# Kernel tuning notes

Measured on AMD Instinct MI355X. Metric: run time of the kernel, lower is better.

The kernel has to match this reference:

```python
"""Hybrid chunk-causal streaming-encoder trunk: DEPTH layers, each with parallel head groups.

Per layer:
  h   = RMSNorm(x)
  P   = h @ W_in    (one combined input projection; columns split among the head groups)
  A   = multi-head latent attention with low-rank q / kv compression, a decoupled rotary key,
        per-head QK RMS-norm and a block-causal chunk mask, swept over 128-query blocks
  Bm  = chunked attention: each 64-frame chunk attends to itself and the previous 8 chunks
        (a gathered 9-chunk key band), per-head QK RMS-norm and a learned
        clipped-relative-distance bias per head
  x  += concat(GroupRMSNorm(A), GroupRMSNorm(Bm)) @ W_out
  x  += W_down( silu(g) * u ),  [g|u] = causal depthwise conv3( RMSNorm(x) @ W_up )

Inputs:  x (BATCH, SEQ, D_MODEL) float32, positions (BATCH, SEQ) int32, per-layer weights stacked on a leading DEPTH axis.
Output:  (BATCH, SEQ, D_MODEL).
"""
import jax, jax.numpy as jnp
from jax import lax

D_MODEL = 1024
BATCH = 8
SEQ = 4096
DEPTH = 4

CHUNK = 64
Q_BLOCK = 128
EPS = 1e-6
NEG_INF = -1e30

MLA_HEADS = 8
MLA_NOPE = 64
MLA_ROPE = 32
MLA_QK = MLA_NOPE + MLA_ROPE
MLA_V = 64
Q_LORA = 256
KV_LORA = 128
ROPE_BASE = 10000.0
MLA_WIDTH = MLA_HEADS * MLA_V

CA_HEADS = 8
CA_HEAD_DIM = 64
CA_WIDTH = CA_HEADS * CA_HEAD_DIM
LEFT_CHUNKS = 8
BAND_CHUNKS = LEFT_CHUNKS + 1
BAND = BAND_CHUNKS * CHUNK
REL_CLIP = 128
N_REL = 2 * REL_CLIP + 1

D_MIX = MLA_WIDTH + CA_WIDTH
OFF_CQ = 0
OFF_CKV = OFF_CQ + Q_LORA
OFF_KR = OFF_CKV + KV_LORA
OFF_CA = OFF_KR + MLA_ROPE
IN_COLS = OFF_CA + 3 * CA_WIDTH

D_FF = 2816
CONV_W = 3


def rmsnorm(x, g):
    xf = x.astype(jnp.float32)
    y = xf * lax.rsqrt(jnp.mean(xf * xf, axis=-1, keepdims=True) + EPS)
    return (y * g.astype(jnp.float32)).astype(x.dtype)


def rope_tables(positions):
    inv = ROPE_BASE ** (-jnp.arange(0, MLA_ROPE, 2, dtype=jnp.float32) / MLA_ROPE)
    ang = positions.astype(jnp.float32)[..., None] * inv
    return jnp.cos(ang), jnp.sin(ang)


def apply_rope(t, cos, sin):
    t1, t2 = jnp.split(t.astype(jnp.float32), 2, axis=-1)
    c = cos[:, :, None, :]
    s = sin[:, :, None, :]
    return jnp.concatenate([t1 * c - t2 * s, t1 * s + t2 * c], axis=-1).astype(t.dtype)


def rope_tail(t, cos, sin):
    return jnp.concatenate([t[..., :MLA_NOPE], apply_rope(t[..., MLA_NOPE:], cos, sin)], axis=-1)


def mla_mixer(c_q, c_kv, k_rope, cos, sin, w_uq, w_ukv, g_qa, g_kva, g_qn, g_kn):
    B, S, _ = c_q.shape
    q = (rmsnorm(c_q, g_qa) @ w_uq).reshape(B, S, MLA_HEADS, MLA_QK)
    kv = (rmsnorm(c_kv, g_kva) @ w_ukv).reshape(B, S, MLA_HEADS, MLA_NOPE + MLA_V)
    k_nope, v = kv[..., :MLA_NOPE], kv[..., MLA_NOPE:]
    k_r = jnp.broadcast_to(k_rope[:, :, None, :], (B, S, MLA_HEADS, MLA_ROPE))
    k = jnp.concatenate([k_nope, k_r], axis=-1)
    q = rope_tail(rmsnorm(q, g_qn), cos, sin)
    k = rope_tail(rmsnorm(k, g_kn), cos, sin)
    scale = MLA_QK ** -0.5
    n_qb = S // Q_BLOCK
    q_blocks = q.reshape(B, n_qb, Q_BLOCK, MLA_HEADS, MLA_QK).transpose(1, 0, 2, 3, 4)
    k_chunk = jnp.arange(S) // CHUNK

    def one_block(args):
        qb, bidx = args
        q_chunk = (bidx * Q_BLOCK + jnp.arange(Q_BLOCK)) // CHUNK
        s = jnp.einsum('bqhd,bkhd->bhqk', qb, k).astype(jnp.float32) * scale
        mask = k_chunk[None, :] <= q_chunk[:, None]
        s = jnp.where(mask[None, None], s, NEG_INF)
        p = jax.nn.softmax(s, axis=-1).astype(v.dtype)
        return jnp.einsum('bhqk,bkhd->bqhd', p, v)

    out = lax.map(one_block, (q_blocks, jnp.arange(n_qb)))
    return out.transpose(1, 0, 2, 3, 4).reshape(B, S, MLA_WIDTH)


def chunk_rel_mixer(qkv, rel_bias, g_qn, g_kn):
    B, S, _ = qkv.shape
    nc = S // CHUNK
    qkv = qkv.reshape(B, S, 3, CA_HEADS, CA_HEAD_DIM)
    q = rmsnorm(qkv[:, :, 0], g_qn)
    k = rmsnorm(qkv[:, :, 1], g_kn)
    v = qkv[:, :, 2]
    qc = q.reshape(B, nc, CHUNK, CA_HEADS, CA_HEAD_DIM)

    def band(t):
        tc = t.reshape(B, nc, CHUNK, CA_HEADS, CA_HEAD_DIM)
        tp = jnp.pad(tc, ((0, 0), (LEFT_CHUNKS, 0), (0, 0), (0, 0), (0, 0)))
        return jnp.concatenate([tp[:, j:j + nc] for j in range(BAND_CHUNKS)], axis=2)

    kb, vb = band(k), band(v)
    scale = CA_HEAD_DIM ** -0.5
    s = jnp.einsum('bcqhd,bckhd->bhcqk', qc, kb).astype(jnp.float32) * scale
    qi = jnp.arange(CHUNK)
    kj = jnp.arange(BAND)
    dist = qi[:, None] + LEFT_CHUNKS * CHUNK - kj[None, :]
    idx = jnp.clip(dist, -REL_CLIP, REL_CLIP) + REL_CLIP
    bias = rel_bias[:, idx].astype(jnp.float32)
    valid = (jnp.arange(nc)[:, None] - LEFT_CHUNKS + kj[None, :] // CHUNK) >= 0
    s = jnp.where(valid[None, None, :, None, :], s + bias[None, :, None], NEG_INF)
    p = jax.nn.softmax(s, axis=-1).astype(vb.dtype)
    o = jnp.einsum('bhcqk,bckhd->bcqhd', p, vb)
    return o.reshape(B, S, CA_WIDTH)


def conv_glu_ffn(h, w_up, conv_w, conv_b, w_down):
    S = h.shape[1]
    u = h @ w_up
    up = jnp.pad(u, ((0, 0), (CONV_W - 1, 0), (0, 0)))
    u = sum(up[:, i:i + S] * conv_w[i] for i in range(CONV_W)) + conv_b
    g, val = u[..., :D_FF], u[..., D_FF:]
    return (jax.nn.silu(g) * val) @ w_down


def setup_inputs(seed: int = 0) -> dict:
    key = jax.random.key(seed)
    ks = jax.random.split(key, 24)
    f32 = jnp.float32

    def nrm(k, shape, scale):
        return jax.random.normal(k, shape, f32) * scale

    def gain(k, shape):
        return 1.0 + 0.02 * jax.random.normal(k, shape, f32)

    x = jax.random.normal(ks[0], (BATCH, SEQ, D_MODEL), f32)
    positions = jnp.broadcast_to(jnp.arange(SEQ, dtype=jnp.int32)[None, :], (BATCH, SEQ))
    return {
        "x": x,
        "positions": positions,
        "g_mix": gain(ks[1], (DEPTH, D_MODEL)),
        "w_in": nrm(ks[2], (DEPTH, D_MODEL, IN_COLS), D_MODEL ** -0.5),
        "w_uq": nrm(ks[3], (DEPTH, Q_LORA, MLA_HEADS * MLA_QK), Q_LORA ** -0.5),
        "w_ukv": nrm(ks[4], (DEPTH, KV_LORA, MLA_HEADS * (MLA_NOPE + MLA_V)), KV_LORA ** -0.5),
        "g_q_lora": gain(ks[5], (DEPTH, Q_LORA)),
        "g_kv_lora": gain(ks[6], (DEPTH, KV_LORA)),
        "g_mla_q": gain(ks[7], (DEPTH, MLA_QK)),
        "g_mla_k": gain(ks[8], (DEPTH, MLA_QK)),
        "g_ca_q": gain(ks[9], (DEPTH, CA_HEAD_DIM)),
        "g_ca_k": gain(ks[10], (DEPTH, CA_HEAD_DIM)),
        "rel_bias": nrm(ks[11], (DEPTH, CA_HEADS, N_REL), 0.2),
        "g_out_mla": gain(ks[12], (DEPTH, MLA_WIDTH)),
        "g_out_ca": gain(ks[13], (DEPTH, CA_WIDTH)),
        "w_out": nrm(ks[14], (DEPTH, D_MIX, D_MODEL), D_MIX ** -0.5),
        "g_ffn": gain(ks[15], (DEPTH, D_MODEL)),
        "w_up": nrm(ks[16], (DEPTH, D_MODEL, 2 * D_FF), D_MODEL ** -0.5),
        "conv_w": nrm(ks[17], (DEPTH, CONV_W, 2 * D_FF), CONV_W ** -0.5),
        "conv_b": nrm(ks[18], (DEPTH, 2 * D_FF), 0.02),
        "w_down": nrm(ks[19], (DEPTH, D_FF, D_MODEL), D_FF ** -0.5),
    }


def reference(x, positions, g_mix, w_in, w_uq, w_ukv, g_q_lora, g_kv_lora, g_mla_q, g_mla_k,
              g_ca_q, g_ca_k, rel_bias, g_out_mla, g_out_ca, w_out, g_ffn, w_up, conv_w,
              conv_b, w_down):
    cos, sin = rope_tables(positions)
    for l in range(DEPTH):
        h = rmsnorm(x, g_mix[l])
        proj = h @ w_in[l]
        c_q = proj[..., OFF_CQ:OFF_CKV]
        c_kv = proj[..., OFF_CKV:OFF_KR]
        k_rope = proj[..., OFF_KR:OFF_CA]
        qkv_b = proj[..., OFF_CA:]
        o_a = mla_mixer(c_q, c_kv, k_rope, cos, sin, w_uq[l], w_ukv[l], g_q_lora[l],
                        g_kv_lora[l], g_mla_q[l], g_mla_k[l])
        o_b = chunk_rel_mixer(qkv_b, rel_bias[l], g_ca_q[l], g_ca_k[l])
        o = jnp.concatenate([rmsnorm(o_a, g_out_mla[l]), rmsnorm(o_b, g_out_ca[l])], axis=-1)
        x = x + o @ w_out[l]
        x = x + conv_glu_ffn(rmsnorm(x, g_ffn[l]), w_up[l], conv_w[l], conv_b[l], w_down[l])
    return x
```

## Files before the change

kernel.hip:

```cpp
#include <hip/hip_runtime.h>
#include <hip/hip_cooperative_groups.h>
#include <cstdio>
#include <cstdint>
namespace cg = cooperative_groups;

#define LAS __attribute__((address_space(3)))
typedef unsigned short bf16_t;
typedef short bf16x8 __attribute__((ext_vector_type(8)));
typedef short s16x4 __attribute__((ext_vector_type(4)));
typedef float f32x4 __attribute__((ext_vector_type(4)));
typedef float f32x16 __attribute__((ext_vector_type(16)));
typedef unsigned u32x4 __attribute__((ext_vector_type(4)));
typedef unsigned u32x2 __attribute__((ext_vector_type(2)));

constexpr int T = 32768, S = 4096, NB = 8, DM = 1024, DEPTH = 4;
constexpr int INC = 1952, PW = 2048;
constexpr int DFF = 2816;
constexpr float EPS = 1e-6f;
constexpr int OFF_CKV = 256, OFF_KR = 384, OFF_CA = 512;
constexpr int NTHR = 512, NWAVES = 8;

constexpr size_t MiB = 1u << 20;
constexpr size_t W_LAYER = (size_t)(4 * MiB + MiB / 2 + MiB / 4 + 2 * MiB + 11 * MiB + 5 * MiB + MiB / 2);
constexpr size_t WO_IN = 0, WO_UQ = 4 * MiB, WO_UKV = WO_UQ + MiB / 2, WO_OUT = WO_UKV + MiB / 4, WO_UP = WO_OUT + 2 * MiB, WO_DOWN = WO_UP + 11 * MiB;
constexpr size_t WS_W = 1 * MiB;
constexpr size_t WS_HB = 96 * MiB;
constexpr size_t WS_PB = 160 * MiB;
constexpr size_t WS_QRAW = 288 * MiB;
constexpr size_t WS_KVRAW = 352 * MiB;
constexpr size_t WS_KM = 416 * MiB;
constexpr size_t WS_ACT = 160 * MiB;
constexpr size_t WS_HB2 = 352 * MiB;
constexpr size_t WS_SSQ = 95 * MiB;
constexpr size_t WS_GSS = 464 * MiB;
constexpr size_t WS_U4 = 336 * MiB;
constexpr size_t WS_RKV = 466 * MiB;
constexpr size_t WS_END = 467 * MiB;
static_assert(WS_W + 4 * W_LAYER <= WS_HB, "weights fit");
static_assert(WS_ACT + (size_t)T * DFF * 2 <= WS_KVRAW, "act overlay");

constexpr int RING_BYTES = 131072;
constexpr int XCH_OFF = RING_BYTES;
constexpr int LDS_BYTES = 147456;
constexpr int MISC_OFF = RING_BYTES + 8192;
constexpr int CW_BAR = 4096;
constexpr size_t CTL_ZERO_BYTES = 65536;

__device__ __forceinline__ unsigned f2bf(float f) { unsigned u = __builtin_bit_cast(unsigned, f); return (u + 0x7fffu + ((u >> 16) & 1u)) >> 16; }
__device__ __forceinline__ unsigned pk2(float lo, float hi) { unsigned r; asm volatile("v_cvt_pk_bf16_f32 %0, %1, %2" : "=v"(r) : "v"(lo), "v"(hi)); return r; }
__device__ __forceinline__ float bflo(unsigned u) { return __builtin_bit_cast(float, u << 16); }
__device__ __forceinline__ float bfhi(unsigned u) { return __builtin_bit_cast(float, u & 0xffff0000u); }

__device__ __forceinline__ float sx(float v, int o, int lane) { return __builtin_bit_cast(float, __builtin_amdgcn_ds_bpermute((lane ^ o) << 2, __builtin_bit_cast(int, v))); }

__device__ __forceinline__ float sum4(const float* p) { const f32x4 v = *(const f32x4*)p; return ((v.x + v.y) + v.z) + v.w; }

namespace pg8 {
constexpr int BM = 256, BK = 64, HALF = 128, HTB = HALF * BK * 2, STAGE_BYTES = 8 * HTB, NXCD = 8, WGM = 8;
__host__ __device__ __forceinline__ int lds_byte(int r, int c) { const int st = (r >> 4) * 2 + (c >> 5), rr = r & 15, cc = c & 31, ob = rr * 64 + cc * 2; return st * 1024 + (ob ^ (((ob >> 9) & 1) << 5)); }
__host__ __device__ __forceinline__ void stage_rc(int b, int& R, int& C) { const int st = b / 1024, sb = b % 1024, swz = sb ^ (((sb >> 9) & 1) << 5); R = (st >> 1) * 16 + swz / 64; C = (st & 1) * 32 + (swz % 64) / 2; }
__host__ __device__ __forceinline__ int perm32(int rho) { const int n = rho >> 4, i = rho & 15; return 8 * (i >> 2) + 4 * n + (i & 3); }

struct Unit { int pm, pn; };
struct Gemm { const bf16_t* A; const bf16_t* Bt; int lda, K, a_step, a_off; };

struct StaticOrder {
    int nM, nN, nwg, G, c;
    __device__ void init(int nM_, int nN_, int G_, int c_) { nM = nM_; nN = nN_; nwg = nM * nN; G = G_; c = c_; }
    __device__ bool next(int i, Unit& u) const {
        const long L = (long)i * G + c; if (L >= nwg) return false;
        int wgid = (int)L; { const int q = nwg / NXCD, r = nwg % NXCD, xcd = wgid % NXCD, off = wgid / NXCD; wgid = (xcd < r ? xcd * (q + 1) : r * (q + 1) + (xcd - r) * q) + off; }
        const int nig = WGM * nN, gid = wgid / nig, fm = gid * WGM, gsz = (nM - fm) < WGM ? (nM - fm) : WGM;
        u.pm = fm + ((wgid % nig) % gsz); u.pn = (wgid % nig) / gsz; return true;
    }
};

template <class Epi>
__device__ __forceinline__ void gemm_phase(LAS unsigned char* lds, const Gemm g, const StaticOrder& S, const Epi& E) {
    int tid = threadIdx.x; asm volatile("" : "+v"(tid));
    const int wid = __builtin_amdgcn_readfirstlane(tid >> 6), lane = tid & 63, wr = wid >> 2, wc = wid & 3, fr = lane & 15, fq = lane >> 4;
    const int K = g.K, nt = K / BK, lda = g.lda;
    unsigned voffA[2], voffB[2];
#pragma unroll
    for (int i = 0; i < 2; ++i) { int R, C; stage_rc(tid * 16 + i * 8192, R, C); const int Rb = (R & ~31) + perm32(R & 31);
        voffA[i] = (unsigned)(R * lda + C) * 2u; voffB[i] = (unsigned)(Rb * K + C) * 2u; }
    const size_t kstep = (size_t)(BK * 2);
    const size_t hstepA = (size_t)HALF * lda * 2, hstepB = (size_t)HALF * K * 2;
    const unsigned ldsw = (unsigned)wid * 1024u;
    const int aoff = lds_byte(wr * 64 + fr, fq * 8), boff = lds_byte(wc * 32 + fr, fq * 8);
#define PG8_SA(b, h) (((b) * 2 + (h)) * HTB)
#define PG8_SB(b, h) ((4 + (b) * 2 + (h)) * HTB)
#define PG8_STAGE(bufoff, gbase, voff) do { _Pragma("unroll") for (int _i = 0; _i < 2; ++_i) \
        __builtin_amdgcn_global_load_lds((const unsigned*)((const char*)(gbase) + (voff)[_i]), (LAS unsigned*)(lds + (bufoff) + ldsw + _i * 8192), 16, 0, 0); } while (0)
#define PG8_LDA(dst, b, h) do { _Pragma("unroll") for (int m = 0; m < 4; ++m) _Pragma("unroll") for (int k = 0; k < 2; ++k) dst[m][k] = *(const LAS bf16x8*)(lds + PG8_SA(b, h) + aoff + m * 2048 + k * 1024); } while (0)
#define PG8_LDB(dst, b, h) do { _Pragma("unroll") for (int n = 0; n < 2; ++n) _Pragma("unroll") for (int k = 0; k < 2; ++k) dst[n][k] = *(const LAS bf16x8*)(lds + PG8_SB(b, h) + boff + n * 2048 + k * 1024); } while (0)
#define PG8_MMA(ai, bj, At, Bt) do { __builtin_amdgcn_s_setprio(1); _Pragma("unroll") for (int m = 0; m < 4; ++m) _Pragma("unroll") for (int n = 0; n < 2; ++n) _Pragma("unroll") for (int k = 0; k < 2; ++k) \
        acc[ai][bj][m][n] = __builtin_amdgcn_mfma_f32_16x16x32_bf16(Bt[n][k], At[m][k], acc[ai][bj][m][n], 0, 0, 0); __builtin_amdgcn_s_setprio(0); } while (0)
#define PG8_WAIT_V(n) asm volatile("s_waitcnt vmcnt(" #n ")" ::: "memory")
#define PG8_WAIT_L(n) asm volatile("s_waitcnt lgkmcnt(" #n ")" ::: "memory")
#define PG8_BAR __builtin_amdgcn_s_barrier()
#define PG8_SCHED __builtin_amdgcn_sched_barrier(0)
    Unit cur, nxt; int ui = 0;
    if (!S.next(0, cur)) return;
    f32x4 acc[2][2][4][2];
#pragma unroll
    for (int a = 0; a < 2; ++a)
#pragma unroll
        for (int b = 0; b < 2; ++b)
#pragma unroll
            for (int m = 0; m < 4; ++m)
#pragma unroll
                for (int n = 0; n < 2; ++n) acc[a][b][m][n] = (f32x4){0.f, 0.f, 0.f, 0.f};
    bf16x8 At[4][2], B0[2][2], B1[2][2];
    const char* cA = (const char*)g.A + ((long)cur.pm * g.a_step + g.a_off) * (long)lda * 2; const char* cB = (const char*)g.Bt + (size_t)cur.pn * 2 * hstepB;
    PG8_STAGE(PG8_SB(0, 0), cB, voffB); PG8_STAGE(PG8_SB(0, 1), cB + hstepB, voffB); PG8_STAGE(PG8_SA(0, 0), cA, voffA); PG8_STAGE(PG8_SA(0, 1), cA + hstepA, voffA);
    if (wr == 1) PG8_BAR;
    PG8_WAIT_V(2); PG8_BAR;
    PG8_STAGE(PG8_SB(1, 0), cB + kstep, voffB); PG8_STAGE(PG8_SA(1, 0), cA + kstep, voffA); PG8_STAGE(PG8_SB(1, 1), cB + hstepB + kstep, voffB);
    PG8_WAIT_V(6); PG8_BAR;
    for (;;) {
        const bool has_next = S.next(ui + 1, nxt);
        const char* nA = has_next ? (const char*)g.A + ((long)nxt.pm * g.a_step + g.a_off) * (long)lda * 2 : cA; const char* nB = has_next ? (const char*)g.Bt + (size_t)nxt.pn * 2 * hstepB : cB;
        for (int t = 0; t < nt; t += 2) {
            if constexpr (Epi::MIDK) { if (t == nt / 2) { int t3 = threadIdx.x; asm volatile("" : "+v"(t3)); const int w3 = __builtin_amdgcn_readfirstlane(t3 >> 6); E.mid(acc, cur, w3 >> 2, t3 & 15); } }
            const bool last = (t == nt - 2);
            const char* a1 = cA + (size_t)(t + 1) * kstep;
            const char* a2 = last ? nA : cA + (size_t)(t + 2) * kstep; const char* b2 = last ? nB : cB + (size_t)(t + 2) * kstep;
            const char* a3 = a2 + kstep; const char* b3 = b2 + kstep;
            PG8_LDB(B0, 0, 0); PG8_LDB(B1, 0, 1); PG8_SCHED; PG8_LDA(At, 0, 0); PG8_STAGE(PG8_SA(1, 1), a1 + hstepA, voffA);
            PG8_WAIT_V(8); PG8_WAIT_L(0); PG8_BAR; PG8_MMA(0, 0, At, B0); PG8_MMA(0, 1, At, B1); PG8_BAR; PG8_SCHED;
            PG8_LDA(At, 0, 1); PG8_STAGE(PG8_SB(0, 0), b2, voffB); PG8_STAGE(PG8_SB(0, 1), b2 + hstepB, voffB); PG8_STAGE(PG8_SA(0, 0), a2, voffA);
            PG8_WAIT_V(8); PG8_WAIT_L(0); PG8_BAR; PG8_MMA(1, 0, At, B0); PG8_MMA(1, 1, At, B1); PG8_BAR; PG8_SCHED;
            PG8_LDB(B0, 1, 0); PG8_LDB(B1, 1, 1); PG8_SCHED; PG8_LDA(At, 1, 0); PG8_STAGE(PG8_SA(0, 1), a2 + hstepA, voffA);
            PG8_WAIT_V(8); PG8_WAIT_L(0); PG8_BAR; PG8_MMA(0, 0, At, B0); PG8_MMA(0, 1, At, B1); PG8_BAR; PG8_SCHED;
            PG8_LDA(At, 1, 1); PG8_STAGE(PG8_SB(1, 0), b3, voffB); PG8_STAGE(PG8_SB(1, 1), b3 + hstepB, voffB); PG8_STAGE(PG8_SA(1, 0), a3, voffA);
            PG8_WAIT_V(8); PG8_WAIT_L(0); PG8_BAR; PG8_MMA(1, 0, At, B0); PG8_MMA(1, 1, At, B1); PG8_BAR; PG8_SCHED;
        }
        if (wr == 0) PG8_BAR;
        { int t2 = threadIdx.x; asm volatile("" : "+v"(t2)); const int w2 = __builtin_amdgcn_readfirstlane(t2 >> 6), l2 = t2 & 63;
          E(acc, cur, w2 >> 2, w2 & 3, l2 & 15, l2 >> 4); }
        if (!has_next) break;
#pragma unroll
        for (int a = 0; a < 2; ++a)
#pragma unroll
            for (int b = 0; b < 2; ++b)
#pragma unroll
                for (int m = 0; m < 4; ++m)
#pragma unroll
                    for (int n = 0; n < 2; ++n) acc[a][b][m][n] = (f32x4){0.f, 0.f, 0.f, 0.f};
        cur = nxt; cA = nA; cB = nB; ++ui;
        if (wr == 1) PG8_BAR;
    }
    PG8_WAIT_V(0);
    PG8_BAR;
#undef PG8_SA
#undef PG8_SB
#undef PG8_STAGE
#undef PG8_LDA
#undef PG8_LDB
#undef PG8_MMA
#undef PG8_WAIT_V
#undef PG8_WAIT_L
#undef PG8_BAR
#undef PG8_SCHED
}

struct EpiProj {
    static constexpr bool MIDK = false;
    bf16_t* O; const float* ssq; const float* gq; const float* gk; float* rkvss;
    __device__ __forceinline__ void operator()(f32x4 (&acc)[2][2][4][2], const Unit& u, int wr, int wc, int fr, int fq) const {
        const int row0 = u.pm * BM + wr * 64 + fr, lane = fq * 16 + fr;
        const bool heads = u.pn >= 2 && u.pn < 6;
        f32x4 g[2][2];
        if (heads) { const float* gp = (u.pn < 4 ? gq : gk) + 8 * fq;
#pragma unroll
            for (int bj = 0; bj < 2; ++bj) { g[bj][0] = *(const f32x4*)(gp + 32 * bj); g[bj][1] = *(const f32x4*)(gp + 32 * bj + 4); } }
#pragma unroll
        for (int ai = 0; ai < 2; ++ai)
#pragma unroll
            for (int m = 0; m < 4; ++m) { const int row = row0 + ai * HALF + m * 16;
                const float rs = 1.f / sqrtf(sum4(ssq + 4 * (size_t)row) * (1.f / DM) + EPS);
                f32x4 v[2][2];
#pragma unroll
                for (int bj = 0; bj < 2; ++bj) { v[bj][0] = acc[ai][bj][m][0] * rs; v[bj][1] = acc[ai][bj][m][1] * rs; }
                if (heads) {
                    float ss = 0.f;
#pragma unroll
                    for (int bj = 0; bj < 2; ++bj)
#pragma unroll
                        for (int n = 0; n < 2; ++n) ss += (v[bj][n][0] * v[bj][n][0] + v[bj][n][1] * v[bj][n][1]) + (v[bj][n][2] * v[bj][n][2] + v[bj][n][3] * v[bj][n][3]);
                    ss += sx(ss, 16, lane); ss += sx(ss, 32, lane);
                    const float rn = 1.f / sqrtf(ss * (1.f / 64.f) + EPS);
                    bf16_t* rowp = O + (size_t)row * PW + u.pn * BM + wc * 64 + 8 * fq;
#pragma unroll
                    for (int bj = 0; bj < 2; ++bj) { const f32x4 a = v[bj][0] * rn * g[bj][0], b = v[bj][1] * rn * g[bj][1];
                        u32x4 w; w.x = pk2(a[0], a[1]); w.y = pk2(a[2], a[3]); w.z = pk2(b[0], b[1]); w.w = pk2(b[2], b[3]);
                        *(u32x4*)(rowp + 32 * bj) = w; }
                } else {
                    if (u.pn == 1) {
                        float ss = (v[0][0][0] * v[0][0][0] + v[0][0][1] * v[0][0][1]) + (v[0][0][2] * v[0][0][2] + v[0][0][3] * v[0][0][3]) + (v[0][1][0] * v[0][1][0] + v[0][1][1] * v[0][1][1]) + (v[0][1][2] * v[0][1][2] + v[0][1][3] * v[0][1][3]);
                        ss += sx(ss, 16, lane); ss += sx(ss, 32, lane);
                        if (fq == 0) rkvss[4 * (size_t)row + wc] = ss; }
                    bf16_t* rowp = O + (size_t)row * PW + u.pn * BM + wc * 32 + 8 * fq;
#pragma unroll
                    for (int bj = 0; bj < 2; ++bj) { u32x4 w; w.x = pk2(v[bj][0][0], v[bj][0][1]); w.y = pk2(v[bj][0][2], v[bj][0][3]); w.z = pk2(v[bj][1][0], v[bj][1][1]); w.w = pk2(v[bj][1][2], v[bj][1][3]);
                        *(u32x4*)(rowp + bj * HALF) = w; }
                }
            }
    }
};
struct EpiKV {
    static constexpr bool MIDK = false;
    bf16_t* KM; bf16_t* VO; const bf16_t* P; const float* rkvss; const float* gk; const int* pos;
    __device__ __forceinline__ void operator()(f32x4 (&acc)[2][2][4][2], const Unit& u, int wr, int wc, int fr, int fq) const {
        const int row0 = u.pm * BM + wr * 64 + fr, lane = fq * 16 + fr, head = 2 * u.pn + (wc & 1);
        if (wc >= 2) {
#pragma unroll
            for (int ai = 0; ai < 2; ++ai)
#pragma unroll
                for (int m = 0; m < 4; ++m) { const int row = row0 + ai * HALF + m * 16;
                    const float rkv = 1.f / sqrtf(sum4(rkvss + 4 * (size_t)row) * (1.f / 128.f) + EPS);
                    bf16_t* rowp = VO + (size_t)row * 1024 + head * 128 + 64 + 8 * fq;
#pragma unroll
                    for (int bj = 0; bj < 2; ++bj) { const f32x4 a = acc[ai][bj][m][0] * rkv, b = acc[ai][bj][m][1] * rkv;
                        u32x4 w; w.x = pk2(a[0], a[1]); w.y = pk2(a[2], a[3]); w.z = pk2(b[0], b[1]); w.w = pk2(b[2], b[3]);
                        *(u32x4*)(rowp + 32 * bj) = w; } }
        } else {
            const float inv0 = (fq & 1) ? 0.01f : 1.f;
#pragma unroll
            for (int ai = 0; ai < 2; ++ai)
#pragma unroll
                for (int m = 0; m < 4; ++m) { const int row = row0 + ai * HALF + m * 16;
                    const float rkv = 1.f / sqrtf(sum4(rkvss + 4 * (size_t)row) * (1.f / 128.f) + EPS);
                    const u32x4 kr = *(const u32x4*)(P + (size_t)row * PW + OFF_KR + 8 * fq);
                    float y[8] = {bflo(kr.x), bfhi(kr.x), bflo(kr.y), bfhi(kr.y), bflo(kr.z), bfhi(kr.z), bflo(kr.w), bfhi(kr.w)};
                    f32x4 v[2][2]; float ss = 0.f;
#pragma unroll
                    for (int bj = 0; bj < 2; ++bj)
#pragma unroll
                        for (int n = 0; n < 2; ++n) { v[bj][n] = acc[ai][bj][m][n] * rkv; ss += (v[bj][n][0] * v[bj][n][0] + v[bj][n][1] * v[bj][n][1]) + (v[bj][n][2] * v[bj][n][2] + v[bj][n][3] * v[bj][n][3]); }
#pragma unroll
                    for (int e = 0; e < 8; ++e) ss += y[e] * y[e];
                    ss += sx(ss, 16, lane); ss += sx(ss, 32, lane);
                    const float rn = 1.f / sqrtf(ss * (1.f / 96.f) + EPS);
                    bf16_t* krow = KM + (size_t)row * 768 + head * 96;
                    f32x4 g[2][2], gr[2];
                    { const float* gp = gk + 8 * fq;
#pragma unroll
                      for (int bj = 0; bj < 2; ++bj) { g[bj][0] = *(const f32x4*)(gp + 32 * bj); g[bj][1] = *(const f32x4*)(gp + 32 * bj + 4); }
                      gr[0] = *(const f32x4*)(gk + 64 + 8 * fq); gr[1] = *(const f32x4*)(gk + 64 + 8 * fq + 4); }
#pragma unroll
                    for (int bj = 0; bj < 2; ++bj) { const f32x4 a = v[bj][0] * rn * g[bj][0], b = v[bj][1] * rn * g[bj][1];
                        u32x4 w; w.x = pk2(a[0], a[1]); w.y = pk2(a[2], a[3]); w.z = pk2(b[0], b[1]); w.w = pk2(b[2], b[3]);
                        *(u32x4*)(krow + 32 * bj + 8 * fq) = w; }
                    const float posf = (float)pos[row];
                    float o[8];
#pragma unroll
                    for (int e = 0; e < 8; ++e) {
                        const float ye = y[e] * rn * gr[e >> 2][e & 3], yp = sx(ye, 32, lane);
                        constexpr float rp_[8] = {1.0f, 0.5623413251903491f, 0.31622776601683794f, 0.1778279410038923f, 0.1f, 0.05623413251903491f, 0.03162277660168379f, 0.01778279410038923f};
                        const float ang = posf * (inv0 * rp_[e]);
                        const double rr = (double)ang - 6.283185307179586 * rint((double)ang * 0.15915494309189535);
                        const float c = __cosf((float)rr), sn = __sinf((float)rr);
                        o[e] = fq < 2 ? ye * c - yp * sn : yp * sn + ye * c; }
                    u32x4 w; w.x = pk2(o[0], o[1]); w.y = pk2(o[2], o[3]); w.z = pk2(o[4], o[5]); w.w = pk2(o[6], o[7]);
                    *(u32x4*)(krow + 64 + 8 * fq) = w; }
        }
    }
};
struct EpiBf16 {
    static constexpr bool MIDK = false;
    bf16_t* O; int ldc; const float* ssq;
    __device__ __forceinline__ void operator()(f32x4 (&acc)[2][2][4][2], const Unit& u, int wr, int wc, int fr, int fq) const {
        const int row0 = u.pm * BM + wr * 64 + fr, col0 = u.pn * BM + wc * 32 + 8 * fq;
#pragma unroll
        for (int ai = 0; ai < 2; ++ai)
#pragma unroll
            for (int m = 0; m < 4; ++m) { const int row = row0 + ai * HALF + m * 16; bf16_t* rowp = O + (size_t)row * ldc + col0;
                const float rs = ssq ? 1.f / sqrtf(sum4(ssq + 4 * (size_t)row) * (1.f / DM) + EPS) : 1.f;
#pragma unroll
                for (int bj = 0; bj < 2; ++bj) { const f32x4 v0 = acc[ai][bj][m][0] * rs, v1 = acc[ai][bj][m][1] * rs;
                    u32x4 w; w.x = pk2(v0[0], v0[1]); w.y = pk2(v0[2], v0[3]); w.z = pk2(v1[0], v1[1]); w.w = pk2(v1[2], v1[3]);
                    *(u32x4*)(rowp + bj * HALF) = w; } }
    }
};
template <bool GN> struct EpiResid {
    static constexpr bool MIDK = GN;
    const bf16_t* xin; float* xout; bf16_t* xb; float* ssq; const float* gss; int f32out; LAS float* xch;
    __device__ __forceinline__ void mid(f32x4 (&acc)[2][2][4][2], const Unit& u, int wr, int fr) const {
#pragma unroll
        for (int ai = 0; ai < 2; ++ai)
#pragma unroll
            for (int m = 0; m < 4; ++m) { const int row = u.pm * BM + ai * HALF + wr * 64 + m * 16 + fr;
                const float* gp = gss + 16 * (size_t)row; const float ra = 1.f / sqrtf((sum4(gp) + sum4(gp + 4)) * (1.f / 512.f) + EPS), rb = 1.f / sqrtf((sum4(gp + 8) + sum4(gp + 12)) * (1.f / 512.f) + EPS), q = ra / rb;
#pragma unroll
                for (int bj = 0; bj < 2; ++bj) { acc[ai][bj][m][0] *= q; acc[ai][bj][m][1] *= q; } }
    }
    __device__ __forceinline__ void operator()(f32x4 (&acc)[2][2][4][2], const Unit& u, int wr, int wc, int fr, int fq) const {
        const int row0 = u.pm * BM + wr * 64 + fr, col0 = u.pn * BM + wc * 32 + 8 * fq, lane = fq * 16 + fr;
#pragma unroll
        for (int ai = 0; ai < 2; ++ai) {
            u32x4 pre[4][2];
#pragma unroll
            for (int m = 0; m < 4; ++m) { const size_t off = (size_t)(row0 + ai * HALF + m * 16) * DM + col0;
#pragma unroll
                for (int bj = 0; bj < 2; ++bj) pre[m][bj] = *(const u32x4*)(xin + off + bj * HALF); }
            asm volatile("" ::: "memory");
#pragma unroll
            for (int m = 0; m < 4; ++m) { const int row = row0 + ai * HALF + m * 16; const size_t off = (size_t)row * DM + col0;
                const float rb = GN ? 1.f / sqrtf((sum4(gss + 16 * (size_t)row + 8) + sum4(gss + 16 * (size_t)row + 12)) * (1.f / 512.f) + EPS) : 1.f;
                float ss = 0.f;
#pragma unroll
                for (int bj = 0; bj < 2; ++bj) {
                    const u32x4 p = pre[m][bj];
                    const f32x4 a = (f32x4){bflo(p.x), bfhi(p.x), bflo(p.y), bfhi(p.y)} + acc[ai][bj][m][0] * rb, b = (f32x4){bflo(p.z), bfhi(p.z), bflo(p.w), bfhi(p.w)} + acc[ai][bj][m][1] * rb;
                    if (f32out) { *(f32x4*)(xout + off + bj * HALF) = a; *(f32x4*)(xout + off + bj * HALF + 4) = b; }
                    else { u32x4 w; w.x = pk2(a[0], a[1]); w.y = pk2(a[2], a[3]); w.z = pk2(b[0], b[1]); w.w = pk2(b[2], b[3]);
                        *(u32x4*)(xb + off + bj * HALF) = w; }
                    ss += (a[0] * a[0] + a[1] * a[1]) + (a[2] * a[2] + a[3] * a[3]) + (b[0] * b[0] + b[1] * b[1]) + (b[2] * b[2] + b[3] * b[3]); }
                if (!f32out) { ss += sx(ss, 16, lane); ss += sx(ss, 32, lane);
                    if (fq == 0) xch[(ai * HALF + wr * 64 + m * 16 + fr) * 4 + wc] = ss; } }
        }
        if (!f32out) {
            asm volatile("s_waitcnt lgkmcnt(0)" ::: "memory"); __builtin_amdgcn_s_barrier(); asm volatile("" ::: "memory");
            const int tl = (wr * 4 + wc) * 64 + lane;
            if (tl < 256) { const f32x4 v = *(const LAS f32x4*)(xch + tl * 4); ssq[4 * (size_t)(u.pm * BM + tl) + u.pn] = ((v.x + v.y) + v.z) + v.w; }
        }
    }
};
__device__ __forceinline__ float dpp_ror1(float v) { return __builtin_bit_cast(float, __builtin_amdgcn_update_dpp(0, __builtin_bit_cast(int, v), 0x121, 0xf, 0xf, false)); }
typedef _Float16 h2_t __attribute__((ext_vector_type(2)));
__device__ __forceinline__ int dppi_ror1(int v) { return __builtin_amdgcn_update_dpp(0, v, 0x121, 0xf, 0xf, false); }
__device__ __forceinline__ int dppi_ror2(int v) { return __builtin_amdgcn_update_dpp(0, v, 0x122, 0xf, 0xf, false); }
__device__ __forceinline__ int dppi_shr1(int oldv, int v) { return __builtin_amdgcn_update_dpp(oldv, v, 0x111, 0xf, 0xf, false); }
__device__ __forceinline__ int dppi_shr2(int oldv, int v) { return __builtin_amdgcn_update_dpp(oldv, v, 0x112, 0xf, 0xf, false); }
__device__ __forceinline__ int pkh(float a, float b) { return __builtin_bit_cast(int, __builtin_amdgcn_cvt_pkrtz(a, b)); }
__device__ __forceinline__ float dpp_shr1(float oldv, float v) { return __builtin_bit_cast(float, __builtin_amdgcn_update_dpp(__builtin_bit_cast(int, oldv), __builtin_bit_cast(int, v), 0x111, 0xf, 0xf, false)); }
__device__ __forceinline__ float dpp_shr2(float oldv, float v) { return __builtin_bit_cast(float, __builtin_amdgcn_update_dpp(__builtin_bit_cast(int, oldv), __builtin_bit_cast(int, v), 0x112, 0xf, 0xf, false)); }
__device__ __forceinline__ float dpp_ror2(float v) { return __builtin_bit_cast(float, __builtin_amdgcn_update_dpp(0, __builtin_bit_cast(int, v), 0x122, 0xf, 0xf, false)); }
struct EpiConvGlu {
    static constexpr bool MIDK = false;
    bf16_t* act; const float* cw; const float* cb; LAS float* xch; const float* ssq; float* u4;
    __device__ __forceinline__ void operator()(f32x4 (&acc)[2][2][4][2], const Unit& u, int wr, int wc, int fr, int fq) const {
        const int colw = wc * 32 + 8 * fq;
#pragma unroll
        for (int ai = 0; ai < 2; ++ai)
#pragma unroll
            for (int m = 0; m < 4; ++m) { const int t = u.pm * 256 + ai * HALF + wr * 64 + m * 16 + fr;
                const float rs = 1.f / sqrtf(sum4(ssq + 4 * (size_t)t) * (1.f / DM) + EPS);
#pragma unroll
                for (int bj = 0; bj < 2; ++bj) { acc[ai][bj][m][0] *= rs; acc[ai][bj][m][1] *= rs; } }
        if (wr == 0 && fr < 2) {
#pragma unroll
            for (int bj = 0; bj < 2; ++bj)
#pragma unroll
                for (int n = 0; n < 2; ++n) *(f32x4*)(u4 + ((size_t)u.pm * 4 + fr) * (2 * DFF) + u.pn * 256 + bj * 128 + colw + 4 * n) = acc[0][bj][0][n];
        }
        if (wr == 1 && fr >= 14) {
#pragma unroll
            for (int bj = 0; bj < 2; ++bj)
#pragma unroll
                for (int n = 0; n < 2; ++n) *(f32x4*)(u4 + ((size_t)u.pm * 4 + 2 + (fr - 14)) * (2 * DFF) + u.pn * 256 + bj * 128 + colw + 4 * n) = acc[1][bj][3][n];
        }
        if (fr >= 14) {
#pragma unroll
            for (int ai = 0; ai < 2; ++ai)
#pragma unroll
                for (int bj = 0; bj < 2; ++bj)
#pragma unroll
                    for (int n = 0; n < 2; ++n) *(LAS f32x4*)(xch + ((ai * 2 + wr) * 2 + (fr - 14)) * 256 + bj * 128 + colw + 4 * n) = acc[ai][bj][3][n];
        }
        asm volatile("s_waitcnt lgkmcnt(0)" ::: "memory"); __builtin_amdgcn_s_barrier(); asm volatile("" ::: "memory");
        const int tbase = u.pm * 256;
        const bool seq_start = (u.pm & 15) == 0;
#pragma unroll
        for (int n = 0; n < 2; ++n) {
            const int ch = u.pn * 128 + colw + 4 * n;
            h2_t W0[4], W1[4], W2[4], Bb[4];
            { const f32x4 wg0 = *(const f32x4*)(cw + ch), wg1 = *(const f32x4*)(cw + 2 * DFF + ch), wg2 = *(const f32x4*)(cw + 4 * DFF + ch), bg = *(const f32x4*)(cb + ch);
              const f32x4 wv0 = *(const f32x4*)(cw + DFF + ch), wv1 = *(const f32x4*)(cw + 3 * DFF + ch), wv2 = *(const f32x4*)(cw + 5 * DFF + ch), bv = *(const f32x4*)(cb + DFF + ch);
#pragma unroll
              for (int j = 0; j < 4; ++j) { W0[j] = __builtin_bit_cast(h2_t, pkh(wg0[j], wv0[j])); W1[j] = __builtin_bit_cast(h2_t, pkh(wg1[j], wv1[j]));
                  W2[j] = __builtin_bit_cast(h2_t, pkh(wg2[j], wv2[j])); Bb[j] = __builtin_bit_cast(h2_t, pkh(bg[j], bv[j])); } }
#pragma unroll
            for (int ai = 0; ai < 2; ++ai) {
                const int strip = ai * 2 + wr;
                int X1[4] = {0, 0, 0, 0}, X2[4] = {0, 0, 0, 0};
                if (strip > 0 && fr < 2) {
                    const LAS float* xp = xch + ((strip - 1) * 2) * 256 + colw + 4 * n;
                    const f32x4 xg1 = *(const LAS f32x4*)(xp + 256), xv1 = *(const LAS f32x4*)(xp + 256 + 128);
                    const f32x4 xg2 = *(const LAS f32x4*)(xp + fr * 256), xv2 = *(const LAS f32x4*)(xp + fr * 256 + 128);
#pragma unroll
                    for (int j = 0; j < 4; ++j) { X1[j] = pkh(xg1[j], xv1[j]); X2[j] = pkh(xg2[j], xv2[j]); }
                }
                int Pp[4] = {0, 0, 0, 0};
#pragma unroll
                for (int m = 0; m < 4; ++m) {
                    const int lr = ai * HALF + wr * 64 + m * 16 + fr, t = tbase + lr, sp = t & (S - 1);
                    const int t0u = tbase + ai * HALF + wr * 64 + m * 16;
                    const bool has_start = ((t0u + 15) & (S - 1)) < 17;
                    float o[4];
#pragma unroll
                    for (int j = 0; j < 4; ++j) {
                        const int pc = pkh(acc[ai][0][m][n][j], acc[ai][1][m][n][j]);
                        const int o1_ = (m == 0) ? X1[j] : dppi_ror1(Pp[j]), o2_ = (m == 0) ? X2[j] : dppi_ror2(Pp[j]);
                        int s1 = dppi_shr1(o1_, pc), s2 = dppi_shr2(o2_, pc);
                        if (has_start) { s1 = sp >= 1 ? s1 : 0; s2 = sp >= 2 ? s2 : 0; }
                        const h2_t r = W2[j] * __builtin_bit_cast(h2_t, pc) + (W1[j] * __builtin_bit_cast(h2_t, s1) + (W0[j] * __builtin_bit_cast(h2_t, s2) + Bb[j]));
                        const float gg = (float)r.x, vv = (float)r.y;
                        o[j] = gg * __builtin_amdgcn_rcpf(1.f + __builtin_amdgcn_exp2f(-1.44269504f * gg)) * vv;
                        Pp[j] = pc;
                    }
                    if (lr >= 2 || seq_start) { u32x2 w; w.x = pk2(o[0], o[1]); w.y = pk2(o[2], o[3]); *(u32x2*)(act + (size_t)t * DFF + ch) = w; }
                }
            }
        }
    }
};
}

__device__ __forceinline__ s16x4 vtr(const LAS unsigned char* p) { typedef short v4i16 __attribute__((ext_vector_type(4))); return __builtin_bit_cast(s16x4, __builtin_amdgcn_ds_read_tr16_b64_v4i16((LAS v4i16*)p)); }

template <int DQK, bool CA>
__device__ __forceinline__ void attn_tile(const LAS unsigned char* kb_, const LAS unsigned char* vb_, const bf16x8 (&qf)[DQK / 16], f32x16& o0, f32x16& o1, float& mrun, f32x16& osum,
                                          const LAS float* tab, int dl, int qi, int h, float cscale) {
    constexpr int KP = DQK * 2 + 16, NS = DQK / 16;
    f32x16 s0, s1;
#pragma unroll
    for (int r = 0; r < 16; ++r) { s0[r] = 0.f; s1[r] = 0.f; }
#pragma unroll
    for (int s = 0; s < NS; ++s) {
        const bf16x8 a0 = *(const LAS bf16x8*)(kb_ + s * 32), a1 = *(const LAS bf16x8*)(kb_ + 32 * KP + s * 32);
        s0 = __builtin_amdgcn_mfma_f32_32x32x16_bf16(a0, qf[s], s0, 0, 0, 0);
        s1 = __builtin_amdgcn_mfma_f32_32x32x16_bf16(a1, qf[s], s1, 0, 0, 0);
    }
    const bool raw = !CA || dl >= 3;
    float off = 0.f;
    if (CA) {
        if (dl >= 3) off = tab[256];
        else {
#pragma unroll
            for (int r = 0; r < 16; ++r) { const int kj = (r & 3) + 8 * (r >> 2) + 4 * h; const int d0 = 64 * dl + qi - kj, d1 = d0 - 32;
                s0[r] = s0[r] * cscale + tab[(d0 < 128 ? d0 : 128) + 128]; s1[r] = s1[r] * cscale + tab[(d1 < 128 ? d1 : 128) + 128]; } }
    }
    float mx = s0[0];
#pragma unroll
    for (int r = 1; r < 16; ++r) mx = fmaxf(mx, s0[r]);
#pragma unroll
    for (int r = 0; r < 16; ++r) mx = fmaxf(mx, s1[r]);
    if (raw) mx = mx * cscale + off;
    { float ua = mx, ub = mx; asm volatile("s_nop 1\n\tv_permlane32_swap_b32 %0, %1" : "+v"(ua), "+v"(ub));
      mx = fmaxf(ua, ub); }
    const float mnew = fmaxf(mrun, mx);
    if (__builtin_amdgcn_ballot_w64(mnew > mrun) != 0ull) {
        const float alpha = __builtin_amdgcn_exp2f(mrun - mnew);
        osum[0] *= alpha;
#pragma unroll
        for (int r = 0; r < 16; ++r) { o0[r] *= alpha; o1[r] *= alpha; }
        mrun = mnew;
    }
    const bf16x8 ones = {16256, 16256, 16256, 16256, 16256, 16256, 16256, 16256};
#pragma unroll
    for (int kb = 0; kb < 2; ++kb) {
        f32x16& sk = kb == 0 ? s0 : s1;
        if (raw) { const float em = off - mrun;
#pragma unroll
            for (int r = 0; r < 16; ++r) sk[r] = __builtin_amdgcn_exp2f(__builtin_fmaf(sk[r], cscale, em)); }
        else {
#pragma unroll
            for (int r = 0; r < 16; ++r) sk[r] = __builtin_amdgcn_exp2f(sk[r] - mrun); }
        bf16x8 pf[2];
#pragma unroll
        for (int s2 = 0; s2 < 2; ++s2) {
            u32x4 a;
            a.x = pk2(sk[8 * s2 + 0], sk[8 * s2 + 1]); a.y = pk2(sk[8 * s2 + 2], sk[8 * s2 + 3]); a.z = pk2(sk[8 * s2 + 4], sk[8 * s2 + 5]); a.w = pk2(sk[8 * s2 + 6], sk[8 * s2 + 7]);
            pf[s2] = __builtin_bit_cast(bf16x8, a);
        }
#pragma unroll
        for (int s2 = 0; s2 < 2; ++s2) {
            const int ro = (32 * kb + 16 * s2) * 64;
            const s16x4 x0 = vtr(vb_ + ro), x1 = vtr(vb_ + ro + 8 * 64), y0 = vtr(vb_ + 4096 + ro), y1 = vtr(vb_ + 4096 + ro + 8 * 64);
            const bf16x8 va = {x0[0], x0[1], x0[2], x0[3], x1[0], x1[1], x1[2], x1[3]};
            const bf16x8 vb2 = {y0[0], y0[1], y0[2], y0[3], y1[0], y1[1], y1[2], y1[3]};
            o0 = __builtin_amdgcn_mfma_f32_32x32x16_bf16(va, pf[s2], o0, 0, 0, 0);
            o1 = __builtin_amdgcn_mfma_f32_32x32x16_bf16(vb2, pf[s2], o1, 0, 0, 0);
            osum = __builtin_amdgcn_mfma_f32_32x32x16_bf16(ones, pf[s2], osum, 0, 0, 0);
        }
    }
}

template <int DQK, bool CA>
__device__ __forceinline__ void attn_unit(LAS unsigned char* lds, const bf16_t* Qh, int qp, const bf16_t* Kh, int kp, const bf16_t* Vh, int vp, bf16_t* Oh,
                                          int tile_lo, int tile_hi, int q0, const float* bias, float cscale, float* gss,
                                          const bf16_t* cqrow0, const float* gqn, const int* posrow0) {
    constexpr int NCH = DQK / 8, KP = DQK * 2 + 16, KBUF = 64 * KP, BUF = KBUF + 8192, NS = DQK / 16;
    constexpr int TAB_OFF = 2 * BUF;
    int tid = threadIdx.x; asm volatile("" : "+v"(tid));
    const int w = __builtin_amdgcn_readfirstlane(tid >> 6), lane = tid & 63, h = lane >> 5, l31 = lane & 31;
    const int cq = (q0 >> 6) + (w >> 1);
    LAS float* tab = (LAS float*)(lds + TAB_OFF);
    if (CA) { if (tid < 257) tab[tid] = bias[tid] * 1.44269504f; }
    u32x4 kA0, kA1 = {0, 0, 0, 0}, vA, kB0, kB1 = {0, 0, 0, 0}, vB;
    const int vrow = tid >> 3, vch = tid & 7;
    const int krow0 = tid / NCH, kch0 = tid % NCH, krow1 = (tid + 512) / NCH, kch1 = (tid + 512) % NCH;
    const bf16_t* vsrc = Vh + (size_t)vrow * vp + vch * 8; const bf16_t* ksrc0 = Kh + (size_t)krow0 * kp + kch0 * 8; const bf16_t* ksrc1 = (tid < 256) ? Kh + (size_t)krow1 * kp + kch1 * 8 : ksrc0;
    const int kdst0 = krow0 * KP + kch0 * 16, kdst1 = krow1 * KP + kch1 * 16, vdst = KBUF + (vch >> 2) * 4096 + vrow * 64 + (vch & 3) * 16;
#define AT_GLOAD(K0, K1, V, tile) do { const int tl_ = (tile) < tile_hi ? (tile) : tile_hi; const size_t k0_ = (size_t)tl_ * 64; V = *(const u32x4*)(vsrc + k0_ * vp); K0 = *(const u32x4*)(ksrc0 + k0_ * kp); \
        if (NCH == 12) K1 = *(const u32x4*)(ksrc1 + k0_ * kp); } while (0)
#define AT_LSTORE(K0, K1, V, buf) do { LAS unsigned char* b_ = lds + (buf) * BUF; *(LAS u32x4*)(b_ + kdst0) = K0; if (NCH == 12 && tid < 256) *(LAS u32x4*)(b_ + kdst1) = K1; \
        *(LAS u32x4*)(b_ + vdst) = V; } while (0)
#define AT_BAR() do { asm volatile("s_waitcnt lgkmcnt(0)" ::: "memory"); __builtin_amdgcn_s_barrier(); asm volatile("" ::: "memory"); } while (0)
    AT_GLOAD(kA0, kA1, vA, tile_lo);
    bf16x8 qf[NS];
    { const bf16_t* qrow = Qh + (size_t)(q0 + 32 * w + l31) * qp + 8 * h;
#pragma unroll
      for (int s = 0; s < NS; ++s) qf[s] = *(const bf16x8*)(qrow + 16 * s); }
    if (!CA) {
        const int trow = q0 + 32 * w + l31;
        float ssc = 0.f;
        { const bf16_t* cq = cqrow0 + (size_t)trow * PW + 128 * h;
#pragma unroll
          for (int k = 0; k < 16; ++k) { const u32x4 a = *(const u32x4*)(cq + 8 * k);
              const float f0 = bflo(a.x), f1 = bfhi(a.x), f2 = bflo(a.y), f3 = bfhi(a.y), f4 = bflo(a.z), f5 = bfhi(a.z), f6 = bflo(a.w), f7 = bfhi(a.w);
              ssc += ((f0 * f0 + f1 * f1) + (f2 * f2 + f3 * f3)) + ((f4 * f4 + f5 * f5) + (f6 * f6 + f7 * f7)); } }
        { float ua = ssc, ub = ssc; asm volatile("s_nop 1\n\tv_permlane32_swap_b32 %0, %1" : "+v"(ua), "+v"(ub)); ssc = ua + ub; }
        const float rq = 1.f / sqrtf(ssc * (1.f / 256.f) + EPS);
        float z[NS][8]; float ssz = 0.f;
#pragma unroll
        for (int s = 0; s < NS; ++s) { const u32x4 a = __builtin_bit_cast(u32x4, qf[s]);
            z[s][0] = bflo(a.x) * rq; z[s][1] = bfhi(a.x) * rq; z[s][2] = bflo(a.y) * rq; z[s][3] = bfhi(a.y) * rq; z[s][4] = bflo(a.z) * rq; z[s][5] = bfhi(a.z) * rq; z[s][6] = bflo(a.w) * rq; z[s][7] = bfhi(a.w) * rq;
#pragma unroll
            for (int e = 0; e < 8; ++e) ssz += z[s][e] * z[s][e]; }
        { float ua = ssz, ub = ssz; asm volatile("s_nop 1\n\tv_permlane32_swap_b32 %0, %1" : "+v"(ua), "+v"(ub)); ssz = ua + ub; }
        const float rn = 1.f / sqrtf(ssz * (1.f / 96.f) + EPS);
#pragma unroll
        for (int s = 0; s < NS; ++s) { const f32x4 g0 = *(const f32x4*)(gqn + 16 * s + 8 * h), g1 = *(const f32x4*)(gqn + 16 * s + 8 * h + 4);
#pragma unroll
            for (int e = 0; e < 4; ++e) { z[s][e] *= rn * g0[e]; z[s][4 + e] *= rn * g1[e]; } }
        const float pos = (float)posrow0[trow];
#pragma unroll
        for (int e = 0; e < 8; ++e) {
            const float inv = exp2f(-(float)(8 * h + e) * (13.287712379549449f / 16.f)), ang = pos * inv;
            const double rr = (double)ang - 6.283185307179586 * rint((double)ang * 0.15915494309189535);
            const float c = __cosf((float)rr), sn = __sinf((float)rr), a = z[4][e], b = z[5][e];
            z[4][e] = a * c - b * sn; z[5][e] = a * sn + b * c; }
#pragma unroll
        for (int s = 0; s < NS; ++s) { u32x4 a; a.x = pk2(z[s][0], z[s][1]); a.y = pk2(z[s][2], z[s][3]); a.z = pk2(z[s][4], z[s][5]); a.w = pk2(z[s][6], z[s][7]); qf[s] = __builtin_bit_cast(bf16x8, a); }
    }
    f32x16 o0, o1;
#pragma unroll
    for (int r = 0; r < 16; ++r) { o0[r] = 0.f; o1[r] = 0.f; }
    float mrun = -1e30f; f32x16 osum;
#pragma unroll
    for (int r = 0; r < 16; ++r) osum[r] = 0.f;
    AT_LSTORE(kA0, kA1, vA, 0);
    AT_GLOAD(kA0, kA1, vA, tile_lo + 1);
    if (w >= 4) __builtin_amdgcn_s_setprio(1);
    AT_BAR();
    const int koff = l31 * KP + h * 16;
    const int voff = KBUF + (4 * h + ((lane & 15) >> 2)) * 64 + (((lane >> 4) & 1) * 16 + (lane & 3) * 4) * 2;
    const int qi = 32 * (w & 1) + l31;
#define AT_BODY(tile, L0, L1, LV, S0, S1, SV, buf) do { \
        AT_GLOAD(L0, L1, LV, (tile) + 2); \
        const bool active_ = CA ? ((tile) >= cq - 8 && (tile) <= cq) : ((tile) <= cq); \
        if (active_) attn_tile<DQK, CA>(lds + (buf) * BUF + koff, lds + (buf) * BUF + voff, qf, o0, o1, mrun, osum, tab, cq - (tile), qi, h, cscale); \
        if ((tile) + 1 <= tile_hi) AT_LSTORE(S0, S1, SV, (buf) ^ 1); \
        AT_BAR(); } while (0)
    for (int tile = tile_lo; tile <= tile_hi; tile += 2) {
        AT_BODY(tile, kB0, kB1, vB, kA0, kA1, vA, 0);
        if (tile + 1 <= tile_hi) AT_BODY(tile + 1, kA0, kA1, vA, kB0, kB1, vB, 1);
    }
    __builtin_amdgcn_s_setprio(0);
    const float inv = 1.f / osum[0];
    { float ss = 0.f;
#pragma unroll
      for (int r = 0; r < 16; ++r) { const float a = o0[r] * inv, b = o1[r] * inv; ss += a * a + b * b; }
      float ua = ss, ub = ss; asm volatile("s_nop 1\n\tv_permlane32_swap_b32 %0, %1" : "+v"(ua), "+v"(ub));
      if (h == 0) gss[16 * (size_t)(q0 + 32 * w + l31)] = ua + ub; }
    bf16_t* orow = Oh + (size_t)(q0 + 32 * w + l31) * DM + 4 * h;
#pragma unroll
    for (int i4 = 0; i4 < 4; ++i4) {
        u32x2 a, b;
        a.x = pk2(o0[4 * i4] * inv, o0[4 * i4 + 1] * inv); a.y = pk2(o0[4 * i4 + 2] * inv, o0[4 * i4 + 3] * inv);
        b.x = pk2(o1[4 * i4] * inv, o1[4 * i4 + 1] * inv); b.y = pk2(o1[4 * i4 + 2] * inv, o1[4 * i4 + 3] * inv);
        *(u32x2*)(orow + 8 * i4) = a; *(u32x2*)(orow + 32 + 8 * i4) = b;
    }
#undef AT_GLOAD
#undef AT_LSTORE
#undef AT_BAR
#undef AT_BODY
}

#define XB_TMO      128
#define XB_XCNT(j)  (256  + 64 * (j))
#define XB_XSUB(j)  (1280 + 64 * (j))
#define XB_XGEN(j)  (2304 + 64 * (j))
#define XB_TOP      3328
#define XB_TOPGEN   3392
#define XCD_BAR_WORDS 3456
#define XB_SPIN_CAP (1u << 18)

__device__ __forceinline__ unsigned xb_ld(unsigned* p)              { return __hip_atomic_load(p, __ATOMIC_RELAXED, __HIP_MEMORY_SCOPE_AGENT); }
__device__ __forceinline__ unsigned xb_add(unsigned* p, unsigned v) { return __hip_atomic_fetch_add(p, v, __ATOMIC_RELAXED, __HIP_MEMORY_SCOPE_AGENT); }
__device__ __forceinline__ unsigned xb_xcc_id() { return (unsigned)__builtin_amdgcn_s_getreg((3 << 11) | 20) & 0xFu; }
#define XB_SPIN(cond, bar) do { unsigned _sp = 0; while (cond) { __builtin_amdgcn_s_sleep(1); \
    if ((++_sp & 255u) == 0u) { if (xb_ld(&(bar)[XB_TMO])) break; if (_sp > XB_SPIN_CAP) { atomicAdd(&(bar)[XB_TMO], 1u); break; } } } } while (0)

struct XcdBarrier {
    unsigned* bar; unsigned x;
    volatile LAS unsigned* st;
};

__device__ __forceinline__ XcdBarrier xcd_barrier_post(unsigned* bar, volatile LAS unsigned* st) {
    XcdBarrier b; b.bar = bar; b.x = xb_xcc_id(); b.st = st;
    if (threadIdx.x == 0) (void)xb_add(&bar[XB_XCNT(b.x)], 1u);
    return b;
}
__device__ __forceinline__ void xcd_barrier_complete(unsigned* bar, unsigned x, unsigned& nloc, unsigned& nx) {
    const unsigned G = gridDim.x * gridDim.y * gridDim.z;
    unsigned sum, cnt, mine, sp = 0u;
    for (;;) {
        sum = 0u; cnt = 0u; mine = 0u;
#pragma unroll
        for (unsigned j = 0; j < 16; ++j) { const unsigned c = xb_ld(&bar[XB_XCNT(j)]); sum += c; cnt += (c > 0u) ? 1u : 0u; mine = (j == x) ? c : mine; }
        if (sum == G) break;
        __builtin_amdgcn_s_sleep(1);
        if ((++sp & 255u) == 0u) { if (xb_ld(&bar[XB_TMO])) break; if (sp > XB_SPIN_CAP) { atomicAdd(&bar[XB_TMO], 1u); break; } }
    }
    nloc = mine > 0u ? mine : 1u; nx = cnt > 0u ? cnt : 1u;
}

__device__ __forceinline__ void xcd_barrier(const XcdBarrier& b) {
    asm volatile("s_waitcnt vmcnt(0)" ::: "memory");
    __syncthreads();
    if (threadIdx.x == 0) {
        unsigned* bar = b.bar;
        __builtin_amdgcn_s_waitcnt(0);
        unsigned nloc = b.st[0], nx = b.st[1];
        if (nloc == 0u) { xcd_barrier_complete(bar, b.x, nloc, nx); b.st[0] = nloc; b.st[1] = nx; }
        const unsigned old = xb_add(&bar[XB_XSUB(b.x)], 1u);
        const unsigned gen = old / nloc;
        if (old + 1u == (gen + 1u) * nloc) {
            __builtin_amdgcn_fence(__ATOMIC_RELEASE, "agent");
            asm volatile("s_waitcnt vmcnt(0)" ::: "memory");
            const unsigned og = xb_add(&bar[XB_TOP], 1u);
            const unsigned tg = og / nx;
            if (og + 1u == (tg + 1u) * nx) xb_add(&bar[XB_TOPGEN], 1u);
            else XB_SPIN(xb_ld(&bar[XB_TOPGEN]) == tg, bar);
            __builtin_amdgcn_fence(__ATOMIC_ACQUIRE, "agent");
            xb_add(&bar[XB_XGEN(b.x)], 1u);
            asm volatile("s_waitcnt vmcnt(0)" ::: "memory");
        } else {
            XB_SPIN(xb_ld(&bar[XB_XGEN(b.x)]) == gen, bar);
            __builtin_amdgcn_fence(__ATOMIC_ACQUIRE, "agent");
            asm volatile("s_waitcnt vmcnt(0)" ::: "memory");
        }
    }
    __syncthreads();
}

struct Args { const void* in[21]; float* out; unsigned char* ws; int ph_lo, ph_hi; };


__device__ __forceinline__ const void* karg(int i) {
    const __attribute__((address_space(4))) char* kp = (const __attribute__((address_space(4))) char*)__builtin_amdgcn_kernarg_segment_ptr();
    unsigned off = (unsigned)i * 8u; asm volatile("" : "+s"(off));
    return *(const void* const __attribute__((address_space(4)))*)(kp + off);
}

__device__ __forceinline__ float wave_sum_(float v, int lane) {
#pragma unroll
    for (int o = 1; o < 64; o <<= 1) v += sx(v, o, lane);
    return v;
}

__device__ __forceinline__ void transpose_item(const float* W, int K, int Nsrc, bf16_t* WT, const float* g0, const float* g1, int mode, int Nd, LAS float* scr, int item, int lane) {
    const int nblk = Nd / 32, kb = item / nblk, nb = item % nblk, k0 = 64 * kb, n0 = 32 * nb;
    int src;
    if (mode == 0) src = n0 < Nsrc ? n0 : -1;
    else if (mode == 4) { const int tq = n0 >> 8, p = n0 & 255, bj = p >> 7, wc = (p >> 5) & 3; src = (2 * tq + (wc & 1)) * 128 + (wc >> 1) * 64 + 32 * bj; }
    else if (mode == 3) {
        if (n0 < 416) src = n0; else if (n0 < 512) src = -1;
        else if (n0 < 1536) { const int tq = (n0 - 512) >> 8, p = (n0 - 512) & 255, bj = p >> 7, wc = (p >> 5) & 3; src = 416 + tq * 256 + wc * 64 + bj * 32; }
        else src = 416 + 1024 + (n0 - 1536);
    }
    else if (mode == 1) { const int hh = n0 / 128, d0 = n0 % 128; src = d0 < 96 ? hh * 96 + d0 : -1; }
    else { const int pn = n0 / 256, j0 = n0 % 256; src = j0 < 128 ? 128 * pn + j0 : DFF + 128 * pn + (j0 - 128); }
#pragma unroll
    for (int i = 0; i < 8; ++i) { const int kk = 8 * i + (lane >> 3), n4 = (lane & 7) * 4; const int k = k0 + kk;
        f32x4 v = {0.f, 0.f, 0.f, 0.f};
        if (src >= 0) { v = *(const f32x4*)(W + (size_t)k * Nsrc + src + n4); if (g0) v *= (g1 && k >= 512) ? g1[k - 512] : g0[k]; }
        scr[kk * 33 + n4] = v.x; scr[kk * 33 + n4 + 1] = v.y; scr[kk * 33 + n4 + 2] = v.z; scr[kk * 33 + n4 + 3] = v.w; }
    asm volatile("s_waitcnt lgkmcnt(0)" ::: "memory");
    const int c = lane & 7;
#pragma unroll
    for (int j = 0; j < 4; ++j) { const int n = (lane >> 3) + 8 * j; const LAS float* s = scr + (8 * c) * 33 + n;
        u32x4 o; o.x = pk2(s[0 * 33], s[1 * 33]); o.y = pk2(s[2 * 33], s[3 * 33]); o.z = pk2(s[4 * 33], s[5 * 33]); o.w = pk2(s[6 * 33], s[7 * 33]);
        *(u32x4*)(WT + (size_t)(n0 + n) * K + k0 + 8 * c) = o; }
    asm volatile("s_waitcnt lgkmcnt(0)" ::: "memory");
}

__global__ void __launch_bounds__(NTHR, 2) fwd_kernel(Args args) {
    extern __shared__ __attribute__((aligned(16))) unsigned char lds_raw[];
    LAS unsigned char* lds = (LAS unsigned char*)lds_raw;
    cg::grid_group grid = cg::this_grid();
    const int G = gridDim.x, bx = blockIdx.x, NGW = G * NWAVES;


    const int lo = args.ph_lo, hi = args.ph_hi;
    { int t0 = threadIdx.x; if (t0 < 4) ((volatile LAS unsigned*)(lds + MISC_OFF))[t0] = 0u; }
    __syncthreads();
    XcdBarrier xbar = xcd_barrier_post((unsigned*)karg(22) + CW_BAR, (volatile LAS unsigned*)(lds + MISC_OFF));
    int ph = 0; int l_ = -1;
#define PHASE_BEGIN if (ph >= lo && ph < hi) { int tid = threadIdx.x; asm volatile("" : "+v"(tid)); const int lane = tid & 63, wave = __builtin_amdgcn_readfirstlane(tid >> 6), gw = bx * NWAVES + wave; (void)lane; (void)gw; unsigned char* ws = (unsigned char*)karg(22); float* xo = (float*)karg(21); (void)xo; \
    bf16_t* HB = (bf16_t*)(ws + WS_HB); bf16_t* PB = (bf16_t*)(ws + WS_PB); bf16_t* QRAW = (bf16_t*)(ws + WS_QRAW); bf16_t* KVRAW = (bf16_t*)(ws + WS_KVRAW); bf16_t* KM = (bf16_t*)(ws + WS_KM); bf16_t* ACT = (bf16_t*)(ws + WS_ACT); \
    (void)HB; (void)PB; (void)QRAW; (void)KVRAW; (void)KM; (void)ACT; unsigned char* wl = ws + WS_W + (l_ < 0 ? 0 : l_) * W_LAYER; (void)wl; \
    const float* xsrc = (l_ <= 0) ? (const float*)karg(0) : (const float*)xo; (void)xsrc;
#define PHASE_END   if (ph + 1 < hi) { if (hi < 0) grid.sync(); else xcd_barrier(xbar);         } } ++ph;

    PHASE_BEGIN
    {
        LAS float* scr = (LAS float*)(lds + wave * 16384);
        constexpr int I_IN = 16 * 64, I_UQ = 4 * 24, I_UKV = 2 * 32, I_OUT = 16 * 32, I_UP = 16 * 176, I_DN = 44 * 32, I_L = I_IN + I_UQ + I_UKV + I_OUT + I_UP + I_DN;
        for (int it = gw; it < DEPTH * I_L; it += NGW) {
            const int l = it / I_L; int r = it % I_L;
            unsigned char* wl = ws + WS_W + l * W_LAYER;
            if (r < I_IN) { transpose_item((const float*)karg(3) + (size_t)l * DM * INC, DM, INC, (bf16_t*)(wl + WO_IN), (const float*)karg(2) + l * DM, nullptr, 3, PW, scr, r, lane); continue; } r -= I_IN;
            if (r < I_UQ) { transpose_item((const float*)karg(4) + (size_t)l * 256 * 768, 256, 768, (bf16_t*)(wl + WO_UQ), (const float*)karg(6) + l * 256, nullptr, 0, 768, scr, r, lane); continue; } r -= I_UQ;
            if (r < I_UKV) { transpose_item((const float*)karg(5) + (size_t)l * 128 * 1024, 128, 1024, (bf16_t*)(wl + WO_UKV), (const float*)karg(7) + l * 128, nullptr, 4, 1024, scr, r, lane); continue; } r -= I_UKV;
            if (r < I_OUT) { transpose_item((const float*)karg(15) + (size_t)l * DM * DM, DM, DM, (bf16_t*)(wl + WO_OUT), (const float*)karg(13) + l * 512, (const float*)karg(14) + l * 512, 0, DM, scr, r, lane); continue; } r -= I_OUT;
            if (r < I_UP) { transpose_item((const float*)karg(17) + (size_t)l * DM * 2 * DFF, DM, 2 * DFF, (bf16_t*)(wl + WO_UP), (const float*)karg(16) + l * DM, nullptr, 2, 2 * DFF, scr, r, lane); continue; } r -= I_UP;
            transpose_item((const float*)karg(20) + (size_t)l * DFF * DM, DFF, DM, (bf16_t*)(wl + WO_DOWN), nullptr, nullptr, 0, DM, scr, r, lane);
        }
    }

        {
            float* ssq = (float*)(ws + WS_SSQ);
            const float* x0 = (const float*)karg(0);
            for (int m = gw; m < T; m += NGW) {
                const f32x4* xr = (const f32x4*)(x0 + (size_t)m * DM) + lane;
                f32x4 v[4]; float s = 0.f;
#pragma unroll
                for (int j = 0; j < 4; ++j) { v[j] = xr[64 * j]; s += (v[j].x * v[j].x + v[j].y * v[j].y) + (v[j].z * v[j].z + v[j].w * v[j].w); }
                s = wave_sum_(s, lane);
                u32x2* o8 = (u32x2*)((bf16_t*)xo + (size_t)m * DM) + lane;
#pragma unroll
                for (int j = 0; j < 4; ++j) { u32x2 w; w.x = pk2(v[j].x, v[j].y); w.y = pk2(v[j].z, v[j].w); o8[64 * j] = w; }
                if (lane == 0) *(f32x4*)(ssq + 4 * (size_t)m) = (f32x4){s, 0.f, 0.f, 0.f};
            }
        }
    PHASE_END

    for (int l = 0; l < DEPTH; ++l) {
        l_ = l;


        PHASE_BEGIN
        { pg8::Gemm g{(const bf16_t*)xo, (const bf16_t*)(wl + WO_IN), DM, DM, 256, 0}; pg8::StaticOrder So; So.init(T / 256, PW / 256, G, bx);
          pg8::EpiProj E{PB, (const float*)(ws + WS_SSQ), (const float*)karg(10) + l * 64, (const float*)karg(11) + l * 64, (float*)(ws + WS_RKV)}; pg8::gemm_phase(lds, g, So, E); }
        PHASE_END

        PHASE_BEGIN
        { pg8::Gemm g{PB, (const bf16_t*)(wl + WO_UQ), PW, 256, 256, 0}; pg8::StaticOrder So; So.init(T / 256, 3, G, bx);
          pg8::EpiBf16 E{QRAW, 1024, nullptr}; pg8::gemm_phase(lds, g, So, E); }
        { pg8::Gemm g{PB + OFF_CKV, (const bf16_t*)(wl + WO_UKV), PW, 128, 256, 0}; pg8::StaticOrder So; So.init(T / 256, 4, G, bx);
          pg8::EpiKV E{KM, KVRAW, PB, (const float*)(ws + WS_RKV), (const float*)karg(9) + l * 96, (const int*)karg(1)}; pg8::gemm_phase(lds, g, So, E); }
        PHASE_END


        PHASE_BEGIN
        {
            const float* relb = (const float*)karg(12) + (size_t)l * 8 * 257;
            float* gssb = (float*)(ws + WS_GSS);
            for (int i = 0;; ++i) {
                const int L = i * G + bx; if (L >= 2048) break;
                if (L < 1024) {
                    const int r = L >> 8, jj = L & 255, gq_ = jj >> 6, bh = jj & 63, b = bh >> 3, hh = bh & 7;
                    const int qb = (r & 1) ? (12 - 4 * r) + gq_ : (15 - 4 * r) - gq_;
                    const size_t rb = (size_t)b * S;
                    attn_unit<96, false>(lds, QRAW + rb * 1024 + hh * 96, 1024, KM + rb * 768 + hh * 96, 768, KVRAW + rb * 1024 + hh * 128 + 64, 1024, HB + rb * DM + hh * 64,
                                         0, 4 * qb + 3, qb * 256, nullptr, 0.10206207261596575f * 1.44269504f, gssb + 16 * rb + hh, PB + rb * PW, (const float*)karg(8) + l * 96, (const int*)karg(1) + rb);
                } else {
                    const int v = L - 1024, bh = v & 63, cgp = v >> 6, b = bh >> 3, hh = bh & 7;
                    const size_t rb = (size_t)b * S;
                    const int tlo = 4 * cgp - 8 < 0 ? 0 : 4 * cgp - 8;
                    attn_unit<64, true>(lds, PB + rb * PW + OFF_CA + hh * 64, PW, PB + rb * PW + OFF_CA + 512 + hh * 64, PW, PB + rb * PW + OFF_CA + 1024 + hh * 64, PW, HB + rb * DM + 512 + hh * 64,
                                        tlo, 4 * cgp + 3, cgp * 256, relb + hh * 257, 0.125f * 1.44269504f, gssb + 16 * rb + 8 + hh, nullptr, nullptr, nullptr);
                }
            }
        }
        PHASE_END


        PHASE_BEGIN
        { pg8::Gemm g{HB, (const bf16_t*)(wl + WO_OUT), DM, DM, 256, 0}; pg8::StaticOrder So; So.init(T / 256, 4, G, bx);
          pg8::EpiResid<true> E{(const bf16_t*)xo, nullptr, (bf16_t*)(ws + WS_HB2), (float*)(ws + WS_SSQ) + 4 * (size_t)T, (const float*)(ws + WS_GSS), 0, (LAS float*)(lds + XCH_OFF)}; pg8::gemm_phase(lds, g, So, E); }
        PHASE_END


        PHASE_BEGIN
        { pg8::Gemm g{(const bf16_t*)(ws + WS_HB2), (const bf16_t*)(wl + WO_UP), DM, DM, 256, 0}; pg8::StaticOrder So; So.init(T / 256, 22, G, bx);
          pg8::EpiConvGlu E{ACT, (const float*)karg(18) + (size_t)l * 3 * 2 * DFF, (const float*)karg(19) + (size_t)l * 2 * DFF, (LAS float*)(lds + XCH_OFF), (const float*)(ws + WS_SSQ) + 4 * (size_t)T, (float*)(ws + WS_U4)};
          pg8::gemm_phase(lds, g, So, E); }
        PHASE_END

        PHASE_BEGIN
        { pg8::Gemm g{ACT, (const bf16_t*)(wl + WO_DOWN), DFF, DFF, 256, 0}; pg8::StaticOrder So; So.init(T / 256, 4, G, bx);
          {
              const float* u4 = (const float*)(ws + WS_U4); const float* cw = (const float*)karg(18) + (size_t)l * 3 * 2 * DFF; const float* cb = (const float*)karg(19) + (size_t)l * 2 * DFF;
              pg8::Unit uu;
              for (int i = 0; So.next(i, uu); ++i) {
                  const int pm = uu.pm; if ((pm & 15) == 0) continue;
                  for (int idx = tid; idx < 2 * DFF; idx += NTHR) {
                      const int r = idx / DFF, ch = idx % DFF;
                      const int pc = (ch >> 7) * 256 + (ch & 127);
                      const float* cur = u4 + ((size_t)pm * 4) * (2 * DFF); const float* prv = u4 + ((size_t)(pm - 1) * 4) * (2 * DFF);
                      const float g0 = cur[(size_t)r * (2 * DFF) + pc], v0 = cur[(size_t)r * (2 * DFF) + pc + 128];
                      const float g1 = r == 0 ? prv[(size_t)3 * (2 * DFF) + pc] : cur[pc], v1 = r == 0 ? prv[(size_t)3 * (2 * DFF) + pc + 128] : cur[pc + 128];
                      const float g2 = prv[(size_t)(2 + r) * (2 * DFF) + pc], v2 = prv[(size_t)(2 + r) * (2 * DFF) + pc + 128];
                      const float gg = cw[4 * DFF + ch] * g0 + cw[2 * DFF + ch] * g1 + cw[ch] * g2 + cb[ch];
                      const float vv = cw[5 * DFF + ch] * v0 + cw[3 * DFF + ch] * v1 + cw[DFF + ch] * v2 + cb[DFF + ch];
                      const float o = gg * __builtin_amdgcn_rcpf(1.f + __builtin_amdgcn_exp2f(-1.44269504f * gg)) * vv;
                      ACT[(size_t)(256 * pm + r) * DFF + ch] = (bf16_t)f2bf(o);
                  }
              }
              asm volatile("s_waitcnt vmcnt(0)" ::: "memory"); __syncthreads();
          }
          pg8::EpiResid<false> E{(const bf16_t*)(ws + WS_HB2), xo, (bf16_t*)xo, (float*)(ws + WS_SSQ), nullptr, l == DEPTH - 1 ? 1 : 0, (LAS float*)(lds + XCH_OFF)}; pg8::gemm_phase(lds, g, So, E); }
        PHASE_END
    }
}

constexpr int N_PHASES = 1 + 6 * DEPTH;
#ifndef N_LAUNCH_SPLIT
#define N_LAUNCH_SPLIT 0
#endif

extern "C" void kernel_launch(void* const* d_in, const int* in_sizes, int n_in, void* d_out, int out_size, void* d_ws, size_t ws_size, hipStream_t stream) {
    static int grid = 0;
    if (grid == 0) {
        if (n_in != 21 || ws_size < WS_END) { fprintf(stderr, "kernel_launch: unexpected n_in %d / ws %zu\n", n_in, ws_size); grid = -1; return; }
        int dev = 0, cus = 0, per_cu = 0;
        hipGetDevice(&dev); hipDeviceGetAttribute(&cus, hipDeviceAttributeMultiprocessorCount, dev);
        hipFuncSetAttribute((const void*)fwd_kernel, hipFuncAttributeMaxDynamicSharedMemorySize, LDS_BYTES);
        hipOccupancyMaxActiveBlocksPerMultiprocessor(&per_cu, (const void*)fwd_kernel, NTHR, LDS_BYTES);
        (void)hipGetLastError();
        if (per_cu < 1) { fprintf(stderr, "kernel_launch: occupancy query says %d blocks/CU\n", per_cu); per_cu = 1; }
        grid = cus;
    }
    if (grid < 0) return;
    if (hipMemsetAsync(d_ws, 0, CTL_ZERO_BYTES, stream) != hipSuccess) { fprintf(stderr, "memset failed\n"); return; }
    Args a{};
    for (int i = 0; i < 21; ++i) a.in[i] = d_in[i];
    a.out = (float*)d_out; a.ws = (unsigned char*)d_ws;
#if N_LAUNCH_SPLIT
    for (int p = 0; p < N_PHASES; ++p) { a.ph_lo = p; a.ph_hi = p + 1; void* kargs[] = {&a};
        hipError_t e = hipLaunchCooperativeKernel((const void*)fwd_kernel, dim3(grid), dim3(NTHR), kargs, LDS_BYTES, stream);
        if (e != hipSuccess) { fprintf(stderr, "launch %d failed: %s\n", p, hipGetErrorString(e)); break; } }
#else
    a.ph_lo = 0; a.ph_hi = N_PHASES; void* kargs[] = {&a};
    hipError_t e = hipLaunchCooperativeKernel((const void*)fwd_kernel, dim3(grid), dim3(NTHR), kargs, LDS_BYTES, stream);
    if (e != hipSuccess) fprintf(stderr, "cooperative launch failed: %s (grid %d)\n", hipGetErrorString(e), grid);
#endif
}
```

Before: 5.451 ms.

## Use a fixed softmax max bound from norm-gain bounds to skip online rescaling

Per layer, the kernel computes an upper bound on the attention logits for both mixers. Because Q and K are RMS-normed, each logit is bounded by the head dimension times the largest Q gain times the largest K gain times the scale, plus the largest relative bias. When the bound is small enough, attention uses this fixed offset in place of the running max, dropping the per-tile max reduction, permlane swap and rescale branch. It also replaces the inline-asm bf16 pack with compiler conversion and derives thread ids via mbcnt plus a wave index passed down. The fixed max can underflow exp when real logits sit far below the bound; the 40-unit guard limits but does not remove this.

```diff
diff --git a/kernel.hip b/kernel.hip
--- a/kernel.hip
+++ b/kernel.hip
@@ -47,11 +47,16 @@
 constexpr size_t CTL_ZERO_BYTES = 65536;
 
 __device__ __forceinline__ unsigned f2bf(float f) { unsigned u = __builtin_bit_cast(unsigned, f); return (u + 0x7fffu + ((u >> 16) & 1u)) >> 16; }
+typedef float f32x2_t __attribute__((ext_vector_type(2)));
+typedef __bf16 bf16x2_t __attribute__((ext_vector_type(2)));
+__device__ __forceinline__ unsigned pk2a(float lo, float hi) { return __builtin_bit_cast(unsigned, __builtin_convertvector((f32x2_t){lo, hi}, bf16x2_t)); }
 __device__ __forceinline__ unsigned pk2(float lo, float hi) { unsigned r; asm volatile("v_cvt_pk_bf16_f32 %0, %1, %2" : "=v"(r) : "v"(lo), "v"(hi)); return r; }
 __device__ __forceinline__ float bflo(unsigned u) { return __builtin_bit_cast(float, u << 16); }
 __device__ __forceinline__ float bfhi(unsigned u) { return __builtin_bit_cast(float, u & 0xffff0000u); }
 
 __device__ __forceinline__ float sx(float v, int o, int lane) { return __builtin_bit_cast(float, __builtin_amdgcn_ds_bpermute((lane ^ o) << 2, __builtin_bit_cast(int, v))); }
+
+__device__ __forceinline__ int tid_of(int wid0) { int l; asm volatile("v_mbcnt_lo_u32_b32 %0, -1, 0\n\tv_mbcnt_hi_u32_b32 %0, -1, %0" : "=v"(l)); return (wid0 << 6) | l; }
 
 __device__ __forceinline__ float sum4(const float* p) { const f32x4 v = *(const f32x4*)p; return ((v.x + v.y) + v.z) + v.w; }
 
@@ -76,8 +81,8 @@
 };
 
 template <class Epi>
-__device__ __forceinline__ void gemm_phase(LAS unsigned char* lds, const Gemm g, const StaticOrder& S, const Epi& E) {
-    int tid = threadIdx.x; asm volatile("" : "+v"(tid));
+__device__ __forceinline__ void gemm_phase(LAS unsigned char* lds, const Gemm g, const StaticOrder& S, const Epi& E, int wid0) {
+    int tid = tid_of(wid0);
     const int wid = __builtin_amdgcn_readfirstlane(tid >> 6), lane = tid & 63, wr = wid >> 2, wc = wid & 3, fr = lane & 15, fq = lane >> 4;
     const int K = g.K, nt = K / BK, lda = g.lda;
     unsigned voffA[2], voffB[2];
@@ -122,7 +127,7 @@
         const bool has_next = S.next(ui + 1, nxt);
         const char* nA = has_next ? (const char*)g.A + ((long)nxt.pm * g.a_step + g.a_off) * (long)lda * 2 : cA; const char* nB = has_next ? (const char*)g.Bt + (size_t)nxt.pn * 2 * hstepB : cB;
         for (int t = 0; t < nt; t += 2) {
-            if constexpr (Epi::MIDK) { if (t == nt / 2) { int t3 = threadIdx.x; asm volatile("" : "+v"(t3)); const int w3 = __builtin_amdgcn_readfirstlane(t3 >> 6); E.mid(acc, cur, w3 >> 2, t3 & 15); } }
+            if constexpr (Epi::MIDK) { if (t == nt / 2) { int t3 = tid_of(wid0); const int w3 = __builtin_amdgcn_readfirstlane(t3 >> 6); E.mid(acc, cur, w3 >> 2, t3 & 15); } }
             const bool last = (t == nt - 2);
             const char* a1 = cA + (size_t)(t + 1) * kstep;
             const char* a2 = last ? nA : cA + (size_t)(t + 2) * kstep; const char* b2 = last ? nB : cB + (size_t)(t + 2) * kstep;
@@ -137,7 +142,7 @@
             PG8_WAIT_V(8); PG8_WAIT_L(0); PG8_BAR; PG8_MMA(1, 0, At, B0); PG8_MMA(1, 1, At, B1); PG8_BAR; PG8_SCHED;
         }
         if (wr == 0) PG8_BAR;
-        { int t2 = threadIdx.x; asm volatile("" : "+v"(t2)); const int w2 = __builtin_amdgcn_readfirstlane(t2 >> 6), l2 = t2 & 63;
+        { int t2 = tid_of(wid0); const int w2 = __builtin_amdgcn_readfirstlane(t2 >> 6), l2 = t2 & 63;
           E(acc, cur, w2 >> 2, w2 & 3, l2 & 15, l2 >> 4); }
         if (!has_next) break;
 #pragma unroll
@@ -421,7 +426,7 @@
 
 __device__ __forceinline__ s16x4 vtr(const LAS unsigned char* p) { typedef short v4i16 __attribute__((ext_vector_type(4))); return __builtin_bit_cast(s16x4, __builtin_amdgcn_ds_read_tr16_b64_v4i16((LAS v4i16*)p)); }
 
-template <int DQK, bool CA>
+template <int DQK, bool CA, bool FIXM>
 __device__ __forceinline__ void attn_tile(const LAS unsigned char* kb_, const LAS unsigned char* vb_, const bf16x8 (&qf)[DQK / 16], f32x16& o0, f32x16& o1, float& mrun, f32x16& osum,
                                           const LAS float* tab, int dl, int qi, int h, float cscale) {
     constexpr int KP = DQK * 2 + 16, NS = DQK / 16;
@@ -434,46 +439,44 @@
         s0 = __builtin_amdgcn_mfma_f32_32x32x16_bf16(a0, qf[s], s0, 0, 0, 0);
         s1 = __builtin_amdgcn_mfma_f32_32x32x16_bf16(a1, qf[s], s1, 0, 0, 0);
     }
-    const bool raw = !CA || dl >= 3;
-    float off = 0.f;
     if (CA) {
-        if (dl >= 3) off = tab[256];
+        if (dl >= 3) { const float bc = tab[256];
+#pragma unroll
+            for (int r = 0; r < 16; ++r) { s0[r] = s0[r] * cscale + bc; s1[r] = s1[r] * cscale + bc; } }
         else {
 #pragma unroll
             for (int r = 0; r < 16; ++r) { const int kj = (r & 3) + 8 * (r >> 2) + 4 * h; const int d0 = 64 * dl + qi - kj, d1 = d0 - 32;
                 s0[r] = s0[r] * cscale + tab[(d0 < 128 ? d0 : 128) + 128]; s1[r] = s1[r] * cscale + tab[(d1 < 128 ? d1 : 128) + 128]; } }
     }
-    float mx = s0[0];
-#pragma unroll
-    for (int r = 1; r < 16; ++r) mx = fmaxf(mx, s0[r]);
-#pragma unroll
-    for (int r = 0; r < 16; ++r) mx = fmaxf(mx, s1[r]);
-    if (raw) mx = mx * cscale + off;
-    { float ua = mx, ub = mx; asm volatile("s_nop 1\n\tv_permlane32_swap_b32 %0, %1" : "+v"(ua), "+v"(ub));
-      mx = fmaxf(ua, ub); }
-    const float mnew = fmaxf(mrun, mx);
-    if (__builtin_amdgcn_ballot_w64(mnew > mrun) != 0ull) {
-        const float alpha = __builtin_amdgcn_exp2f(mrun - mnew);
-        osum[0] *= alpha;
-#pragma unroll
-        for (int r = 0; r < 16; ++r) { o0[r] *= alpha; o1[r] *= alpha; }
-        mrun = mnew;
+    if (!FIXM) {
+        float mx = s0[0];
+#pragma unroll
+        for (int r = 1; r < 16; ++r) mx = fmaxf(mx, s0[r]);
+#pragma unroll
+        for (int r = 0; r < 16; ++r) mx = fmaxf(mx, s1[r]);
+        if (!CA) mx *= cscale;
+        { float ua = mx, ub = mx; asm volatile("s_nop 1\n\tv_permlane32_swap_b32 %0, %1" : "+v"(ua), "+v"(ub));
+          mx = fmaxf(ua, ub); }
+        const float mnew = fmaxf(mrun, mx);
+        if (__builtin_amdgcn_ballot_w64(mnew > mrun) != 0ull) {
+            const float alpha = __builtin_amdgcn_exp2f(mrun - mnew);
+            osum[0] *= alpha;
+#pragma unroll
+            for (int r = 0; r < 16; ++r) { o0[r] *= alpha; o1[r] *= alpha; }
+            mrun = mnew;
+        }
     }
     const bf16x8 ones = {16256, 16256, 16256, 16256, 16256, 16256, 16256, 16256};
 #pragma unroll
     for (int kb = 0; kb < 2; ++kb) {
         f32x16& sk = kb == 0 ? s0 : s1;
-        if (raw) { const float em = off - mrun;
-#pragma unroll
-            for (int r = 0; r < 16; ++r) sk[r] = __builtin_amdgcn_exp2f(__builtin_fmaf(sk[r], cscale, em)); }
-        else {
-#pragma unroll
-            for (int r = 0; r < 16; ++r) sk[r] = __builtin_amdgcn_exp2f(sk[r] - mrun); }
+#pragma unroll
+        for (int r = 0; r < 16; ++r) sk[r] = CA ? __builtin_amdgcn_exp2f(FIXM ? sk[r] : sk[r] - mrun) : __builtin_amdgcn_exp2f(__builtin_fmaf(sk[r], cscale, -mrun));
         bf16x8 pf[2];
 #pragma unroll
         for (int s2 = 0; s2 < 2; ++s2) {
             u32x4 a;
-            a.x = pk2(sk[8 * s2 + 0], sk[8 * s2 + 1]); a.y = pk2(sk[8 * s2 + 2], sk[8 * s2 + 3]); a.z = pk2(sk[8 * s2 + 4], sk[8 * s2 + 5]); a.w = pk2(sk[8 * s2 + 6], sk[8 * s2 + 7]);
+            a.x = pk2a(sk[8 * s2 + 0], sk[8 * s2 + 1]); a.y = pk2a(sk[8 * s2 + 2], sk[8 * s2 + 3]); a.z = pk2a(sk[8 * s2 + 4], sk[8 * s2 + 5]); a.w = pk2a(sk[8 * s2 + 6], sk[8 * s2 + 7]);
             pf[s2] = __builtin_bit_cast(bf16x8, a);
         }
 #pragma unroll
@@ -489,17 +492,17 @@
     }
 }
 
-template <int DQK, bool CA>
+template <int DQK, bool CA, bool FIXM>
 __device__ __forceinline__ void attn_unit(LAS unsigned char* lds, const bf16_t* Qh, int qp, const bf16_t* Kh, int kp, const bf16_t* Vh, int vp, bf16_t* Oh,
                                           int tile_lo, int tile_hi, int q0, const float* bias, float cscale, float* gss,
-                                          const bf16_t* cqrow0, const float* gqn, const int* posrow0) {
+                                          const bf16_t* cqrow0, const float* gqn, const int* posrow0, float mfix, int wid0) {
     constexpr int NCH = DQK / 8, KP = DQK * 2 + 16, KBUF = 64 * KP, BUF = KBUF + 8192, NS = DQK / 16;
     constexpr int TAB_OFF = 2 * BUF;
-    int tid = threadIdx.x; asm volatile("" : "+v"(tid));
-    const int w = __builtin_amdgcn_readfirstlane(tid >> 6), lane = tid & 63, h = lane >> 5, l31 = lane & 31;
+    int tid = tid_of(wid0);
+    const int w = wid0, lane = tid & 63, h = lane >> 5, l31 = lane & 31;
     const int cq = (q0 >> 6) + (w >> 1);
     LAS float* tab = (LAS float*)(lds + TAB_OFF);
-    if (CA) { if (tid < 257) tab[tid] = bias[tid] * 1.44269504f; }
+    if (CA) { if (tid < 257) tab[tid] = bias[tid] * 1.44269504f - (FIXM ? mfix : 0.f); }
     u32x4 kA0, kA1 = {0, 0, 0, 0}, vA, kB0, kB1 = {0, 0, 0, 0}, vB;
     const int vrow = tid >> 3, vch = tid & 7;
     const int krow0 = tid / NCH, kch0 = tid % NCH, krow1 = (tid + 512) / NCH, kch1 = (tid + 512) % NCH;
@@ -545,12 +548,12 @@
             const float c = __cosf((float)rr), sn = __sinf((float)rr), a = z[4][e], b = z[5][e];
             z[4][e] = a * c - b * sn; z[5][e] = a * sn + b * c; }
 #pragma unroll
-        for (int s = 0; s < NS; ++s) { u32x4 a; a.x = pk2(z[s][0], z[s][1]); a.y = pk2(z[s][2], z[s][3]); a.z = pk2(z[s][4], z[s][5]); a.w = pk2(z[s][6], z[s][7]); qf[s] = __builtin_bit_cast(bf16x8, a); }
+        for (int s = 0; s < NS; ++s) { u32x4 a; a.x = pk2a(z[s][0], z[s][1]); a.y = pk2a(z[s][2], z[s][3]); a.z = pk2a(z[s][4], z[s][5]); a.w = pk2a(z[s][6], z[s][7]); qf[s] = __builtin_bit_cast(bf16x8, a); }
     }
     f32x16 o0, o1;
 #pragma unroll
     for (int r = 0; r < 16; ++r) { o0[r] = 0.f; o1[r] = 0.f; }
-    float mrun = -1e30f; f32x16 osum;
+    float mrun = FIXM ? (CA ? 0.f : mfix) : -1e30f; f32x16 osum;
 #pragma unroll
     for (int r = 0; r < 16; ++r) osum[r] = 0.f;
     AT_LSTORE(kA0, kA1, vA, 0);
@@ -563,7 +566,7 @@
 #define AT_BODY(tile, L0, L1, LV, S0, S1, SV, buf) do { \
         AT_GLOAD(L0, L1, LV, (tile) + 2); \
         const bool active_ = CA ? ((tile) >= cq - 8 && (tile) <= cq) : ((tile) <= cq); \
-        if (active_) attn_tile<DQK, CA>(lds + (buf) * BUF + koff, lds + (buf) * BUF + voff, qf, o0, o1, mrun, osum, tab, cq - (tile), qi, h, cscale); \
+        if (active_) attn_tile<DQK, CA, FIXM>(lds + (buf) * BUF + koff, lds + (buf) * BUF + voff, qf, o0, o1, mrun, osum, tab, cq - (tile), qi, h, cscale); \
         if ((tile) + 1 <= tile_hi) AT_LSTORE(S0, S1, SV, (buf) ^ 1); \
         AT_BAR(); } while (0)
     for (int tile = tile_lo; tile <= tile_hi; tile += 2) {
@@ -581,8 +584,8 @@
 #pragma unroll
     for (int i4 = 0; i4 < 4; ++i4) {
         u32x2 a, b;
-        a.x = pk2(o0[4 * i4] * inv, o0[4 * i4 + 1] * inv); a.y = pk2(o0[4 * i4 + 2] * inv, o0[4 * i4 + 3] * inv);
-        b.x = pk2(o1[4 * i4] * inv, o1[4 * i4 + 1] * inv); b.y = pk2(o1[4 * i4 + 2] * inv, o1[4 * i4 + 3] * inv);
+        a.x = pk2a(o0[4 * i4] * inv, o0[4 * i4 + 1] * inv); a.y = pk2a(o0[4 * i4 + 2] * inv, o0[4 * i4 + 3] * inv);
+        b.x = pk2a(o1[4 * i4] * inv, o1[4 * i4 + 1] * inv); b.y = pk2a(o1[4 * i4 + 2] * inv, o1[4 * i4 + 3] * inv);
         *(u32x2*)(orow + 8 * i4) = a; *(u32x2*)(orow + 32 + 8 * i4) = b;
     }
 #undef AT_GLOAD
@@ -708,11 +711,12 @@
 
 
     const int lo = args.ph_lo, hi = args.ph_hi;
+    const int wid0 = __builtin_amdgcn_readfirstlane(threadIdx.x >> 6);
     { int t0 = threadIdx.x; if (t0 < 4) ((volatile LAS unsigned*)(lds + MISC_OFF))[t0] = 0u; }
     __syncthreads();
     XcdBarrier xbar = xcd_barrier_post((unsigned*)karg(22) + CW_BAR, (volatile LAS unsigned*)(lds + MISC_OFF));
     int ph = 0; int l_ = -1;
-#define PHASE_BEGIN if (ph >= lo && ph < hi) { int tid = threadIdx.x; asm volatile("" : "+v"(tid)); const int lane = tid & 63, wave = __builtin_amdgcn_readfirstlane(tid >> 6), gw = bx * NWAVES + wave; (void)lane; (void)gw; unsigned char* ws = (unsigned char*)karg(22); float* xo = (float*)karg(21); (void)xo; \
+#define PHASE_BEGIN if (ph >= lo && ph < hi) { int tid = tid_of(wid0); const int lane = tid & 63, wave = wid0, gw = bx * NWAVES + wave; (void)lane; (void)gw; unsigned char* ws = (unsigned char*)karg(22); float* xo = (float*)karg(21); (void)xo; \
     bf16_t* HB = (bf16_t*)(ws + WS_HB); bf16_t* PB = (bf16_t*)(ws + WS_PB); bf16_t* QRAW = (bf16_t*)(ws + WS_QRAW); bf16_t* KVRAW = (bf16_t*)(ws + WS_KVRAW); bf16_t* KM = (bf16_t*)(ws + WS_KM); bf16_t* ACT = (bf16_t*)(ws + WS_ACT); \
     (void)HB; (void)PB; (void)QRAW; (void)KVRAW; (void)KM; (void)ACT; unsigned char* wl = ws + WS_W + (l_ < 0 ? 0 : l_) * W_LAYER; (void)wl; \
     const float* xsrc = (l_ <= 0) ? (const float*)karg(0) : (const float*)xo; (void)xsrc;
@@ -757,14 +761,14 @@
 
         PHASE_BEGIN
         { pg8::Gemm g{(const bf16_t*)xo, (const bf16_t*)(wl + WO_IN), DM, DM, 256, 0}; pg8::StaticOrder So; So.init(T / 256, PW / 256, G, bx);
-          pg8::EpiProj E{PB, (const float*)(ws + WS_SSQ), (const float*)karg(10) + l * 64, (const float*)karg(11) + l * 64, (float*)(ws + WS_RKV)}; pg8::gemm_phase(lds, g, So, E); }
+          pg8::EpiProj E{PB, (const float*)(ws + WS_SSQ), (const float*)karg(10) + l * 64, (const float*)karg(11) + l * 64, (float*)(ws + WS_RKV)}; pg8::gemm_phase(lds, g, So, E, wid0); }
         PHASE_END
 
         PHASE_BEGIN
         { pg8::Gemm g{PB, (const bf16_t*)(wl + WO_UQ), PW, 256, 256, 0}; pg8::StaticOrder So; So.init(T / 256, 3, G, bx);
-          pg8::EpiBf16 E{QRAW, 1024, nullptr}; pg8::gemm_phase(lds, g, So, E); }
+          pg8::EpiBf16 E{QRAW, 1024, nullptr}; pg8::gemm_phase(lds, g, So, E, wid0); }
         { pg8::Gemm g{PB + OFF_CKV, (const bf16_t*)(wl + WO_UKV), PW, 128, 256, 0}; pg8::StaticOrder So; So.init(T / 256, 4, G, bx);
-          pg8::EpiKV E{KM, KVRAW, PB, (const float*)(ws + WS_RKV), (const float*)karg(9) + l * 96, (const int*)karg(1)}; pg8::gemm_phase(lds, g, So, E); }
+          pg8::EpiKV E{KM, KVRAW, PB, (const float*)(ws + WS_RKV), (const float*)karg(9) + l * 96, (const int*)karg(1)}; pg8::gemm_phase(lds, g, So, E, wid0); }
         PHASE_END
 
 
@@ -772,20 +776,37 @@
         {
             const float* relb = (const float*)karg(12) + (size_t)l * 8 * 257;
             float* gssb = (float*)(ws + WS_GSS);
+            float bmla, bca;
+            { const float* gq_ = (const float*)karg(8) + l * 96; const float* gk_ = (const float*)karg(9) + l * 96;
+              const float* gcq_ = (const float*)karg(10) + l * 64; const float* gck_ = (const float*)karg(11) + l * 64;
+              float a = fmaxf(fabsf(gq_[lane]), lane < 32 ? fabsf(gq_[64 + lane]) : 0.f), b = fmaxf(fabsf(gk_[lane]), lane < 32 ? fabsf(gk_[64 + lane]) : 0.f);
+              float c = fabsf(gcq_[lane]), d = fabsf(gck_[lane]), e = -1e30f;
+              for (int i = lane; i < 8 * 257; i += 64) e = fmaxf(e, relb[i]);
+#pragma unroll
+              for (int o = 1; o < 64; o <<= 1) { a = fmaxf(a, sx(a, o, lane)); b = fmaxf(b, sx(b, o, lane)); c = fmaxf(c, sx(c, o, lane)); d = fmaxf(d, sx(d, o, lane)); e = fmaxf(e, sx(e, o, lane)); }
+              bmla = 96.f * a * b * (0.10206207261596575f * 1.44269504f) * 1.03f + 0.5f;
+              bca = 64.f * c * d * (0.125f * 1.44269504f) * 1.03f + e * 1.44269504f + 0.5f; }
+            bmla = __builtin_bit_cast(float, __builtin_amdgcn_readfirstlane(__builtin_bit_cast(int, bmla))); bca = __builtin_bit_cast(float, __builtin_amdgcn_readfirstlane(__builtin_bit_cast(int, bca)));
+            const bool fixm = (bmla < 40.f) && (bca < 40.f) && (bca > -40.f);
+
             for (int i = 0;; ++i) {
                 const int L = i * G + bx; if (L >= 2048) break;
                 if (L < 1024) {
                     const int r = L >> 8, jj = L & 255, gq_ = jj >> 6, bh = jj & 63, b = bh >> 3, hh = bh & 7;
                     const int qb = (r & 1) ? (12 - 4 * r) + gq_ : (15 - 4 * r) - gq_;
                     const size_t rb = (size_t)b * S;
-                    attn_unit<96, false>(lds, QRAW + rb * 1024 + hh * 96, 1024, KM + rb * 768 + hh * 96, 768, KVRAW + rb * 1024 + hh * 128 + 64, 1024, HB + rb * DM + hh * 64,
-                                         0, 4 * qb + 3, qb * 256, nullptr, 0.10206207261596575f * 1.44269504f, gssb + 16 * rb + hh, PB + rb * PW, (const float*)karg(8) + l * 96, (const int*)karg(1) + rb);
+                    if (fixm) attn_unit<96, false, true>(lds, QRAW + rb * 1024 + hh * 96, 1024, KM + rb * 768 + hh * 96, 768, KVRAW + rb * 1024 + hh * 128 + 64, 1024, HB + rb * DM + hh * 64,
+                                         0, 4 * qb + 3, qb * 256, nullptr, 0.10206207261596575f * 1.44269504f, gssb + 16 * rb + hh, PB + rb * PW, (const float*)karg(8) + l * 96, (const int*)karg(1) + rb, bmla, wid0);
+                    else attn_unit<96, false, false>(lds, QRAW + rb * 1024 + hh * 96, 1024, KM + rb * 768 + hh * 96, 768, KVRAW + rb * 1024 + hh * 128 + 64, 1024, HB + rb * DM + hh * 64,
+                                         0, 4 * qb + 3, qb * 256, nullptr, 0.10206207261596575f * 1.44269504f, gssb + 16 * rb + hh, PB + rb * PW, (const float*)karg(8) + l * 96, (const int*)karg(1) + rb, 0.f, wid0);
                 } else {
                     const int v = L - 1024, bh = v & 63, cgp = v >> 6, b = bh >> 3, hh = bh & 7;
                     const size_t rb = (size_t)b * S;
                     const int tlo = 4 * cgp - 8 < 0 ? 0 : 4 * cgp - 8;
-                    attn_unit<64, true>(lds, PB + rb * PW + OFF_CA + hh * 64, PW, PB + rb * PW + OFF_CA + 512 + hh * 64, PW, PB + rb * PW + OFF_CA + 1024 + hh * 64, PW, HB + rb * DM + 512 + hh * 64,
-                                        tlo, 4 * cgp + 3, cgp * 256, relb + hh * 257, 0.125f * 1.44269504f, gssb + 16 * rb + 8 + hh, nullptr, nullptr, nullptr);
+                    if (fixm) attn_unit<64, true, true>(lds, PB + rb * PW + OFF_CA + hh * 64, PW, PB + rb * PW + OFF_CA + 512 + hh * 64, PW, PB + rb * PW + OFF_CA + 1024 + hh * 64, PW, HB + rb * DM + 512 + hh * 64,
+                                        tlo, 4 * cgp + 3, cgp * 256, relb + hh * 257, 0.125f * 1.44269504f, gssb + 16 * rb + 8 + hh, nullptr, nullptr, nullptr, bca, wid0);
+                    else attn_unit<64, true, false>(lds, PB + rb * PW + OFF_CA + hh * 64, PW, PB + rb * PW + OFF_CA + 512 + hh * 64, PW, PB + rb * PW + OFF_CA + 1024 + hh * 64, PW, HB + rb * DM + 512 + hh * 64,
+                                        tlo, 4 * cgp + 3, cgp * 256, relb + hh * 257, 0.125f * 1.44269504f, gssb + 16 * rb + 8 + hh, nullptr, nullptr, nullptr, 0.f, wid0);
                 }
             }
         }
@@ -794,14 +815,14 @@
 
         PHASE_BEGIN
         { pg8::Gemm g{HB, (const bf16_t*)(wl + WO_OUT), DM, DM, 256, 0}; pg8::StaticOrder So; So.init(T / 256, 4, G, bx);
-          pg8::EpiResid<true> E{(const bf16_t*)xo, nullptr, (bf16_t*)(ws + WS_HB2), (float*)(ws + WS_SSQ) + 4 * (size_t)T, (const float*)(ws + WS_GSS), 0, (LAS float*)(lds + XCH_OFF)}; pg8::gemm_phase(lds, g, So, E); }
+          pg8::EpiResid<true> E{(const bf16_t*)xo, nullptr, (bf16_t*)(ws + WS_HB2), (float*)(ws + WS_SSQ) + 4 * (size_t)T, (const float*)(ws + WS_GSS), 0, (LAS float*)(lds + XCH_OFF)}; pg8::gemm_phase(lds, g, So, E, wid0); }
         PHASE_END
 
 
         PHASE_BEGIN
         { pg8::Gemm g{(const bf16_t*)(ws + WS_HB2), (const bf16_t*)(wl + WO_UP), DM, DM, 256, 0}; pg8::StaticOrder So; So.init(T / 256, 22, G, bx);
           pg8::EpiConvGlu E{ACT, (const float*)karg(18) + (size_t)l * 3 * 2 * DFF, (const float*)karg(19) + (size_t)l * 2 * DFF, (LAS float*)(lds + XCH_OFF), (const float*)(ws + WS_SSQ) + 4 * (size_t)T, (float*)(ws + WS_U4)};
-          pg8::gemm_phase(lds, g, So, E); }
+          pg8::gemm_phase(lds, g, So, E, wid0); }
         PHASE_END
 
         PHASE_BEGIN
@@ -826,7 +847,7 @@
               }
               asm volatile("s_waitcnt vmcnt(0)" ::: "memory"); __syncthreads();
           }
-          pg8::EpiResid<false> E{(const bf16_t*)(ws + WS_HB2), xo, (bf16_t*)xo, (float*)(ws + WS_SSQ), nullptr, l == DEPTH - 1 ? 1 : 0, (LAS float*)(lds + XCH_OFF)}; pg8::gemm_phase(lds, g, So, E); }
+          pg8::EpiResid<false> E{(const bf16_t*)(ws + WS_HB2), xo, (bf16_t*)xo, (float*)(ws + WS_SSQ), nullptr, l == DEPTH - 1 ? 1 : 0, (LAS float*)(lds + XCH_OFF)}; pg8::gemm_phase(lds, g, So, E, wid0); }
         PHASE_END
     }
 }
```

Result: faster. 5.318 ms, median of 2 (-2.4%).
